# Kernel tuning notes

Measured on AMD Instinct MI355X. Metric: run time of the kernel, lower is better.

The kernel has to match this reference:

```python
"""Hybrid decoder layer: a macaron pair of half-step SwiGLU FFNs around a Griffin-style
gated parallel merge of two causal token mixers sharing one normalised input and one
combined input projection:
  (A) LongNet-style dilated sliding-window attention, three head groups with
      (window, dilation) = (128,1), (512,4), (2048,16), partial rotary (first quarter of
      each head, theta 500000), group outputs merged by their softmax denominators;
  (B) RWKV-7 time mixing (token shift, data-dependent decay, in-context learning rate,
      vector-valued delta-rule state update, per-head group norm, bonus term, output gate).
Each branch is projected to D_MODEL, multiplied by a per-channel sigmoid gate computed
from the normalised input, summed, and passed through one output projection.

Input  x: (BATCH, SEQ, D_MODEL) float32 residual stream (all other inputs are weights).
Output  : (BATCH, SEQ, D_MODEL), after DEPTH layers and a final RMSNorm.
"""
import jax
import jax.numpy as jnp
from jax import lax

D_MODEL = 1024
BATCH = 8
SEQ = 8192
DEPTH = 1

NORM_EPS = 1e-6
D_FF = 2816

ATTN_HEAD_DIM = 64
ATTN_HEADS_PER_GROUP = 4
ATTN_GROUPS = ((128, 1), (512, 4), (2048, 16))
N_ATTN_GROUPS = 3
ATTN_WIDTH = N_ATTN_GROUPS * ATTN_HEADS_PER_GROUP * ATTN_HEAD_DIM
ATTN_OUT_WIDTH = ATTN_HEADS_PER_GROUP * ATTN_HEAD_DIM
ROPE_THETA = 500000.0
ROPE_DIM = ATTN_HEAD_DIM // 4

RWKV_HEAD_DIM = 64
RWKV_WIDTH = D_MODEL
RWKV_HEADS = RWKV_WIDTH // RWKV_HEAD_DIM
DECAY_LORA = 64
ICLR_LORA = 64
GATE_LORA = 160
RWKV_GN_EPS = 64e-5
RWKV_STREAM = 3 * RWKV_WIDTH + DECAY_LORA + ICLR_LORA + GATE_LORA

IN_COLS = 3 * ATTN_WIDTH + RWKV_STREAM + 2 * D_MODEL


def rms_norm(x, gain):
    xf = x.astype(jnp.float32)
    y = xf * lax.rsqrt(jnp.mean(xf * xf, axis=-1, keepdims=True) + NORM_EPS)
    return (y * gain.astype(jnp.float32)).astype(x.dtype)


def swiglu(h, w_gate, w_up, w_down):
    return (jax.nn.silu(h @ w_gate) * (h @ w_up)) @ w_down


def partial_rope(x, positions):
    half = ROPE_DIM // 2
    inv_freq = jnp.power(ROPE_THETA, -jnp.arange(half, dtype=jnp.float32) * (2.0 / ROPE_DIM))
    ang = positions.astype(jnp.float32)[:, None] * inv_freq[None, :]
    cos = jnp.cos(ang)[None, :, None, :]
    sin = jnp.sin(ang)[None, :, None, :]
    xr = x[..., :ROPE_DIM].astype(jnp.float32)
    x1, x2 = xr[..., :half], xr[..., half:]
    rot = jnp.concatenate([x1 * cos - x2 * sin, x2 * cos + x1 * sin], axis=-1).astype(x.dtype)
    return jnp.concatenate([rot, x[..., ROPE_DIM:]], axis=-1)


def dilated_group(q, k, v, window, dilation):
    '''Causal dilated sliding window: query t attends t, t-d, ..., t-window.
    q, k, v: (B, S, H, Dh). Keys are gathered by stride: the sequence is split into
    `dilation` residue classes, each a subsequence where the pattern is a plain band of
    n = window // dilation previous elements plus self, swept in banded query blocks of n.
    Returns unnormalised output (B,S,H,Dh), row max (B,S,H), denominator (B,S,H), float32.'''
    B, S, H, Dh = q.shape
    n = window // dilation
    L = S // dilation
    nb = -(-L // n)
    Lp = nb * n

    def to_sub(t):
        t = t.reshape(B, L, dilation, H, Dh).transpose(0, 2, 3, 1, 4)
        t = jnp.pad(t, ((0, 0), (0, 0), (0, 0), (0, Lp - L), (0, 0)))
        return t.reshape(B, dilation, H, nb, n, Dh)

    def with_prev(t):
        prev = jnp.pad(t, ((0, 0), (0, 0), (0, 0), (1, 0), (0, 0), (0, 0)))[:, :, :, :-1]
        return jnp.concatenate([prev, t], axis=4)

    def from_sub(t):
        t = t.reshape(B, dilation, H, Lp, t.shape[-1])[:, :, :, :L]
        return t.transpose(0, 3, 1, 2, 4).reshape(B, S, H, t.shape[-1])

    qb = to_sub(q)
    kw = with_prev(to_sub(k))
    vw = with_prev(to_sub(v))
    s = jnp.einsum('brhiqd,brhikd->brhiqk', qb, kw, preferred_element_type=jnp.float32)
    qi = jnp.arange(n)[:, None]
    ki = jnp.arange(2 * n)[None, :]
    rel = qi + n - ki
    band = (rel >= 0) & (rel <= n)
    blk = jnp.arange(nb)[:, None, None]
    valid = band[None] & ((blk > 0) | (ki[None] >= n))
    s = jnp.where(valid, s, -jnp.inf)
    m = jnp.max(s, axis=-1)
    p = jnp.exp(s - m[..., None])
    l = jnp.sum(p, axis=-1)
    acc = jnp.einsum('brhiqk,brhikd->brhiqd', p, vw.astype(jnp.float32))
    return from_sub(acc), from_sub(m[..., None])[..., 0], from_sub(l[..., None])[..., 0]


def dilated_attention(qkv, positions):
    B, S, _ = qkv.shape
    G, Hg, Dh = N_ATTN_GROUPS, ATTN_HEADS_PER_GROUP, ATTN_HEAD_DIM
    q, k, v = jnp.split(qkv, 3, axis=-1)
    q = partial_rope(q.reshape(B, S, G * Hg, Dh), positions) * (Dh ** -0.5)
    k = partial_rope(k.reshape(B, S, G * Hg, Dh), positions)
    v = v.reshape(B, S, G * Hg, Dh)
    accs, ms, ls = [], [], []
    for g, (window, dilation) in enumerate(ATTN_GROUPS):
        sl = slice(g * Hg, (g + 1) * Hg)
        acc, m, l = dilated_group(q[:, :, sl], k[:, :, sl], v[:, :, sl], window, dilation)
        accs.append(acc)
        ms.append(m)
        ls.append(l)
    m_all = jnp.stack(ms)
    c = jnp.exp(m_all - jnp.max(m_all, axis=0))
    num = jnp.sum(c[..., None] * jnp.stack(accs), axis=0)
    den = jnp.sum(c * jnp.stack(ls), axis=0)
    out = (num / den[..., None]).astype(qkv.dtype)
    return out.reshape(B, S, Hg * Dh)


def token_shift(z, mu):
    prev = jnp.pad(z, ((0, 0), (1, 0), (0, 0)))[:, :-1]
    return z + (prev - z) * mu


def wkv7_scan(r, w, k, v, a, b):
    '''RWKV-7 recurrence per head, state S (B,H,Nv,Nk):
    S_t = S_{t-1} diag(w_t) + (S_{t-1} a_t) b_t^T + v_t k_t^T ;  y_t = S_t r_t.
    Inputs (B,S,H,N) float32; returns (B,S,H,N).'''
    B, S, H, N = r.shape

    def step(state, inp):
        r_t, w_t, k_t, v_t, a_t, b_t = inp
        sa = jnp.einsum('bhvk,bhk->bhv', state, a_t)
        state = (state * w_t[:, :, None, :] + sa[..., None] * b_t[:, :, None, :]
                 + v_t[..., None] * k_t[:, :, None, :])
        return state, jnp.einsum('bhvk,bhk->bhv', state, r_t)

    xs = tuple(jnp.moveaxis(t.astype(jnp.float32), 1, 0) for t in (r, w, k, v, a, b))
    _, ys = lax.scan(step, jnp.zeros((B, H, N, N), jnp.float32), xs)
    return jnp.moveaxis(ys, 0, 1)


def rwkv7_time_mix(z, w0, w2, a0, a2, g2, k_k, k_a, r_k, ln_w, ln_b, w_out):
    B, S, _ = z.shape
    RW, H, N = RWKV_WIDTH, RWKV_HEADS, RWKV_HEAD_DIM
    o1, o2, o3 = RW, 2 * RW, 3 * RW
    o4, o5 = o3 + DECAY_LORA, o3 + DECAY_LORA + ICLR_LORA
    r, k, v = z[..., :o1], z[..., o1:o2], z[..., o2:o3]
    zw, za, zg = z[..., o3:o4], z[..., o4:o5], z[..., o5:]
    logw = -jax.nn.softplus(-(w0 + jnp.tanh(zw) @ w2)) - 0.5
    decay = jnp.exp(-jnp.exp(logw.astype(jnp.float32)))
    a = jax.nn.sigmoid(a0 + za @ a2)
    g = jax.nn.sigmoid(zg) @ g2
    kk = (k * k_k).astype(jnp.float32).reshape(B, S, H, N)
    kk = kk / jnp.maximum(jnp.sqrt(jnp.sum(kk * kk, axis=-1, keepdims=True)), 1e-12)
    k = k * (1.0 + (a - 1.0) * k_a)
    rh = r.reshape(B, S, H, N).astype(jnp.float32)
    kh = k.reshape(B, S, H, N).astype(jnp.float32)
    vh = v.reshape(B, S, H, N).astype(jnp.float32)
    ah = a.reshape(B, S, H, N).astype(jnp.float32)
    y = wkv7_scan(rh, decay.reshape(B, S, H, N), kh, vh, -kk, kk * ah)
    mu = jnp.mean(y, axis=-1, keepdims=True)
    var = jnp.mean(jnp.square(y - mu), axis=-1, keepdims=True)
    yn = ((y - mu) * lax.rsqrt(var + RWKV_GN_EPS)).reshape(B, S, RW)
    yn = yn * ln_w.astype(jnp.float32) + ln_b.astype(jnp.float32)
    bonus = (jnp.sum(rh * kh * r_k.astype(jnp.float32), axis=-1, keepdims=True) * vh).reshape(B, S, RW)
    return ((yn + bonus) * g.astype(jnp.float32)).astype(z.dtype) @ w_out


def hybrid_mixer(h, positions, w_in, gate_bias, attn_w_up, rwkv_mu, rwkv_w0, rwkv_w2, rwkv_a0,
                 rwkv_a2, rwkv_g2, rwkv_k_k, rwkv_k_a, rwkv_r_k, rwkv_ln_w, rwkv_ln_b,
                 rwkv_w_out, w_o):
    proj = h @ w_in
    aw, rs = 3 * ATTN_WIDTH, RWKV_STREAM
    gates = jax.nn.sigmoid(proj[..., aw + rs:] + gate_bias)
    y_attn = dilated_attention(proj[..., :aw], positions) @ attn_w_up
    y_rwkv = rwkv7_time_mix(token_shift(proj[..., aw:aw + rs], rwkv_mu), rwkv_w0, rwkv_w2,
                            rwkv_a0, rwkv_a2, rwkv_g2, rwkv_k_k, rwkv_k_a, rwkv_r_k,
                            rwkv_ln_w, rwkv_ln_b, rwkv_w_out)
    merged = gates[..., :D_MODEL] * y_attn + gates[..., D_MODEL:] * y_rwkv
    return merged @ w_o


def setup_inputs(seed: int = 0) -> dict:
    key = jax.random.key(seed)
    ks = iter(jax.random.split(key, 40))
    f32 = jnp.float32

    def nrm(shape, scale):
        return jax.random.normal(next(ks), shape, f32) * scale

    def gain(shape):
        return 1.0 + 0.05 * jax.random.normal(next(ks), shape, f32)

    L, D, F = DEPTH, D_MODEL, D_FF
    RW, H, N = RWKV_WIDTH, RWKV_HEADS, RWKV_HEAD_DIM
    return {
        'x': nrm((BATCH, SEQ, D), 1.0),
        'ffn1_norm': gain((L, D)),
        'ffn1_w_gate': nrm((L, D, F), D ** -0.5),
        'ffn1_w_up': nrm((L, D, F), D ** -0.5),
        'ffn1_w_down': nrm((L, F, D), F ** -0.5),
        'mix_norm': gain((L, D)),
        'w_in': nrm((L, D, IN_COLS), D ** -0.5),
        'gate_bias': nrm((L, 2 * D), 0.1),
        'attn_w_up': nrm((L, ATTN_OUT_WIDTH, D), ATTN_OUT_WIDTH ** -0.5),
        'rwkv_mu': jax.random.uniform(next(ks), (L, RWKV_STREAM), f32),
        'rwkv_w0': jax.random.uniform(next(ks), (L, RW), f32, -6.0, -1.0),
        'rwkv_w2': nrm((L, DECAY_LORA, RW), 0.1 * DECAY_LORA ** -0.5),
        'rwkv_a0': nrm((L, RW), 0.1),
        'rwkv_a2': nrm((L, ICLR_LORA, RW), 0.1 * ICLR_LORA ** -0.5),
        'rwkv_g2': nrm((L, GATE_LORA, RW), GATE_LORA ** -0.5),
        'rwkv_k_k': 0.85 + 0.05 * jax.random.normal(next(ks), (L, RW), f32),
        'rwkv_k_a': gain((L, RW)),
        'rwkv_r_k': nrm((L, H, N), 0.1),
        'rwkv_ln_w': gain((L, RW)),
        'rwkv_ln_b': nrm((L, RW), 0.02),
        'rwkv_w_out': nrm((L, RW, D), RW ** -0.5),
        'w_o': nrm((L, D, D), D ** -0.5),
        'ffn2_norm': gain((L, D)),
        'ffn2_w_gate': nrm((L, D, F), D ** -0.5),
        'ffn2_w_up': nrm((L, D, F), D ** -0.5),
        'ffn2_w_down': nrm((L, F, D), F ** -0.5),
        'final_norm': gain((D,)),
    }


def reference(x, ffn1_norm, ffn1_w_gate, ffn1_w_up, ffn1_w_down, mix_norm, w_in, gate_bias,
              attn_w_up, rwkv_mu, rwkv_w0, rwkv_w2, rwkv_a0, rwkv_a2, rwkv_g2, rwkv_k_k,
              rwkv_k_a, rwkv_r_k, rwkv_ln_w, rwkv_ln_b, rwkv_w_out, w_o, ffn2_norm,
              ffn2_w_gate, ffn2_w_up, ffn2_w_down, final_norm):
    positions = jnp.arange(x.shape[1], dtype=jnp.int32)
    for layer in range(DEPTH):
        x = x + 0.5 * swiglu(rms_norm(x, ffn1_norm[layer]), ffn1_w_gate[layer],
                             ffn1_w_up[layer], ffn1_w_down[layer])
        x = x + hybrid_mixer(rms_norm(x, mix_norm[layer]), positions, w_in[layer],
                             gate_bias[layer], attn_w_up[layer], rwkv_mu[layer],
                             rwkv_w0[layer], rwkv_w2[layer], rwkv_a0[layer], rwkv_a2[layer],
                             rwkv_g2[layer], rwkv_k_k[layer], rwkv_k_a[layer],
                             rwkv_r_k[layer], rwkv_ln_w[layer], rwkv_ln_b[layer],
                             rwkv_w_out[layer], w_o[layer])
        x = x + 0.5 * swiglu(rms_norm(x, ffn2_norm[layer]), ffn2_w_gate[layer],
                             ffn2_w_up[layer], ffn2_w_down[layer])
    return rms_norm(x, final_norm)
```

## Files before the change

kernel.hip:

```cpp
#include <hip/hip_runtime.h>
#include <hip/hip_cooperative_groups.h>
#include <cstdio>
#include <cstdint>
namespace cg = cooperative_groups;

#ifndef MK_MULTI
#define MK_MULTI 0
#endif
#ifndef ATT_REP
#define ATT_REP 1
#endif
#ifndef PROBE_MASK
#define PROBE_MASK 0u
#endif

__device__ __forceinline__ int lane_id_fresh() { int l; asm volatile("v_mbcnt_lo_u32_b32 %0, -1, 0\n\tv_mbcnt_hi_u32_b32 %0, -1, %0" : "=v"(l)); return l; }
#define KTID(wv) ((wv) * 64 + lane_id_fresh())
namespace pg8 {
#define PG8_LAS __attribute__((address_space(3)))
typedef unsigned short bf16_t;
typedef short bf16x8 __attribute__((ext_vector_type(8)));
typedef float f32x4 __attribute__((ext_vector_type(4)));
typedef unsigned u32x4 __attribute__((ext_vector_type(4)));
constexpr int BM = 256, BK = 64, HALF = 128, HTB = HALF * BK * 2, STAGE_BYTES = 8 * HTB, NXCD = 8, WGM = 8;

__host__ __device__ __forceinline__ int lds_byte(int r, int c) { const int st = (r >> 4) * 2 + (c >> 5), rr = r & 15, cc = c & 31, ob = rr * 64 + cc * 2; return st * 1024 + (ob ^ (((ob >> 9) & 1) << 5)); }
__host__ __device__ __forceinline__ void stage_rc(int b, int& R, int& C) { const int st = b / 1024, sb = b % 1024, swz = sb ^ (((sb >> 9) & 1) << 5); R = (st >> 1) * 16 + swz / 64; C = (st & 1) * 32 + (swz % 64) / 2; }
__host__ __device__ __forceinline__ int perm32(int rho) { const int n = rho >> 4, i = rho & 15; return 8 * (i >> 2) + 4 * n + (i & 3); }

struct Unit { int pm, pn; };
struct Gemm { const bf16_t* A; const bf16_t* Bt; int M, N, K, lda, ldb; };

struct StaticOrder {
    int nM, nN, nwg, G, c;
    __host__ __device__ void init(int M, int N, int G_, int c_) { nM = M / BM; nN = N / BM; nwg = nM * nN; G = G_; c = c_; }
    __host__ __device__ bool next(int i, Unit& u) const {
        const long L = (long)i * G + c; if (L >= nwg) return false;
        int wgid = (int)L; { const int q = nwg / NXCD, r = nwg % NXCD, xcd = wgid % NXCD, off = wgid / NXCD; wgid = (xcd < r ? xcd * (q + 1) : r * (q + 1) + (xcd - r) * q) + off; }
        const int nig = WGM * nN, gid = wgid / nig, fm = gid * WGM, gsz = (nM - fm) < WGM ? (nM - fm) : WGM;
        u.pm = fm + ((wgid % nig) % gsz); u.pn = (wgid % nig) / gsz; return true;
    }
};

__device__ __forceinline__ unsigned cvt_pk_bf16(float lo, float hi) { unsigned r; asm volatile("v_cvt_pk_bf16_f32 %0, %1, %2" : "=v"(r) : "v"(lo), "v"(hi)); return r; }

template <class Op> struct EpiOp {
    Op op;
    __device__ __forceinline__ void operator()(const f32x4 (&acc)[2][2][4][2], const Unit& u, int wr, int wc, int fr, int fq) const {
#pragma unroll
        for (int ai = 0; ai < 2; ++ai)
#pragma unroll
            for (int m = 0; m < 4; ++m) {
                const int row = u.pm * BM + ai * HALF + wr * 64 + m * 16 + fr;
                op(acc[ai][0][m][0], acc[ai][0][m][1], acc[ai][1][m][0], acc[ai][1][m][1], row, u.pn, wc, fq);
                asm volatile("" ::: "memory");
            }
    }
};

template <class Epi, class Sched>
__device__ __forceinline__ void gemm_phase(PG8_LAS unsigned char* lds, const Gemm g, const Sched& S, const Epi& E, const int wv) {
    int tid_ = KTID(wv);
    const int tid = tid_, wid = __builtin_amdgcn_readfirstlane(tid >> 6), lane = tid & 63, wr = wid >> 2, wc = wid & 3, fr = lane & 15, fq = lane >> 4;
    const int K = g.K, nt = K / BK;
    unsigned voffA[2], voffB[2];
#pragma unroll
    for (int i = 0; i < 2; ++i) { int R, C; stage_rc(tid * 16 + i * 8192, R, C); const int Rb = (R & ~31) + perm32(R & 31);
        voffA[i] = (unsigned)(R * g.lda + C) * 2u; voffB[i] = (unsigned)(Rb * g.ldb + C) * 2u; }
    const size_t kstep = (size_t)(BK * 2);
    const size_t hstepA = (size_t)HALF * g.lda * 2, hstepB = (size_t)HALF * g.ldb * 2;
    const size_t tstepA = 2 * hstepA, tstepB = 2 * hstepB;
    const unsigned ldsw = (unsigned)wid * 1024u;
    const int aoff = lds_byte(wr * 64 + fr, fq * 8), boff = lds_byte(wc * 32 + fr, fq * 8);
#define PG8_SA(b, h) (((b) * 2 + (h)) * HTB)
#define PG8_SB(b, h) ((4 + (b) * 2 + (h)) * HTB)
#define PG8_STAGE(bufoff, gbase, voff) do { _Pragma("unroll") for (int _i = 0; _i < 2; ++_i) \
        __builtin_amdgcn_global_load_lds((const unsigned*)((const char*)(gbase) + (voff)[_i]), (PG8_LAS unsigned*)(lds + (bufoff) + ldsw + _i * 8192), 16, 0, 0); } while (0)
#define PG8_LDA(dst, b, h) do { _Pragma("unroll") for (int m = 0; m < 4; ++m) _Pragma("unroll") for (int k = 0; k < 2; ++k) dst[m][k] = *(const PG8_LAS bf16x8*)(lds + PG8_SA(b, h) + aoff + m * 2048 + k * 1024); } while (0)
#define PG8_LDB(dst, b, h) do { _Pragma("unroll") for (int n = 0; n < 2; ++n) _Pragma("unroll") for (int k = 0; k < 2; ++k) dst[n][k] = *(const PG8_LAS bf16x8*)(lds + PG8_SB(b, h) + boff + n * 2048 + k * 1024); } while (0)
#define PG8_MMA(ai, bj, At, Bt) do { __builtin_amdgcn_s_setprio(1); _Pragma("unroll") for (int m = 0; m < 4; ++m) _Pragma("unroll") for (int n = 0; n < 2; ++n) _Pragma("unroll") for (int k = 0; k < 2; ++k) \
        acc[ai][bj][m][n] = __builtin_amdgcn_mfma_f32_16x16x32_bf16(Bt[n][k], At[m][k], acc[ai][bj][m][n], 0, 0, 0); __builtin_amdgcn_s_setprio(0); } while (0)
#define PG8_WAIT_V(n) asm volatile("s_waitcnt vmcnt(" #n ")" ::: "memory")
#define PG8_WAIT_L(n) asm volatile("s_waitcnt lgkmcnt(" #n ")" ::: "memory")
#define PG8_BAR __builtin_amdgcn_s_barrier()
#define PG8_SCHED __builtin_amdgcn_sched_barrier(0)
    Unit cur, nxt; int ui = 0;
    if (!S.next(0, cur)) return;
    f32x4 acc[2][2][4][2];
#pragma unroll
    for (int a = 0; a < 2; ++a)
#pragma unroll
        for (int b = 0; b < 2; ++b)
#pragma unroll
            for (int m = 0; m < 4; ++m)
#pragma unroll
                for (int n = 0; n < 2; ++n) acc[a][b][m][n] = (f32x4){0.f, 0.f, 0.f, 0.f};
    bf16x8 At[4][2], B0[2][2], B1[2][2];
    const char* cA = (const char*)g.A + (size_t)cur.pm * tstepA; const char* cB = (const char*)g.Bt + (size_t)cur.pn * tstepB;
    PG8_STAGE(PG8_SB(0, 0), cB, voffB); PG8_STAGE(PG8_SB(0, 1), cB + hstepB, voffB); PG8_STAGE(PG8_SA(0, 0), cA, voffA); PG8_STAGE(PG8_SA(0, 1), cA + hstepA, voffA);
    if (wr == 1) PG8_BAR;
    PG8_WAIT_V(2); PG8_BAR;
    PG8_STAGE(PG8_SB(1, 0), cB + kstep, voffB); PG8_STAGE(PG8_SA(1, 0), cA + kstep, voffA); PG8_STAGE(PG8_SB(1, 1), cB + hstepB + kstep, voffB);
    PG8_WAIT_V(6); PG8_BAR;
    for (;;) {
        const bool has_next = S.next(ui + 1, nxt);
        const char* nA = has_next ? (const char*)g.A + (size_t)nxt.pm * tstepA : cA; const char* nB = has_next ? (const char*)g.Bt + (size_t)nxt.pn * tstepB : cB;
        for (int t = 0; t < nt; t += 2) {
            const bool last = (t == nt - 2);
            const char* a1 = cA + (size_t)(t + 1) * kstep;
            const char* a2 = last ? nA : cA + (size_t)(t + 2) * kstep; const char* b2 = last ? nB : cB + (size_t)(t + 2) * kstep;
            const char* a3 = a2 + kstep; const char* b3 = b2 + kstep;
            PG8_LDB(B0, 0, 0); PG8_LDB(B1, 0, 1); PG8_SCHED; PG8_LDA(At, 0, 0); PG8_STAGE(PG8_SA(1, 1), a1 + hstepA, voffA);
            PG8_WAIT_V(8); PG8_WAIT_L(0); PG8_BAR; PG8_MMA(0, 0, At, B0); PG8_MMA(0, 1, At, B1); PG8_BAR; PG8_SCHED;
            PG8_LDA(At, 0, 1); PG8_STAGE(PG8_SB(0, 0), b2, voffB); PG8_STAGE(PG8_SB(0, 1), b2 + hstepB, voffB); PG8_STAGE(PG8_SA(0, 0), a2, voffA);
            PG8_WAIT_V(8); PG8_WAIT_L(0); PG8_BAR; PG8_MMA(1, 0, At, B0); PG8_MMA(1, 1, At, B1); PG8_BAR; PG8_SCHED;
            PG8_LDB(B0, 1, 0); PG8_LDB(B1, 1, 1); PG8_SCHED; PG8_LDA(At, 1, 0); PG8_STAGE(PG8_SA(0, 1), a2 + hstepA, voffA);
            PG8_WAIT_V(8); PG8_WAIT_L(0); PG8_BAR; PG8_MMA(0, 0, At, B0); PG8_MMA(0, 1, At, B1); PG8_BAR; PG8_SCHED;
            PG8_LDA(At, 1, 1); PG8_STAGE(PG8_SB(1, 0), b3, voffB); PG8_STAGE(PG8_SB(1, 1), b3 + hstepB, voffB); PG8_STAGE(PG8_SA(1, 0), a3, voffA);
            PG8_WAIT_V(8); PG8_WAIT_L(0); PG8_BAR; PG8_MMA(1, 0, At, B0); PG8_MMA(1, 1, At, B1); PG8_BAR; PG8_SCHED;
        }
        if (wr == 0) PG8_BAR;
        { const int le_ = lane_id_fresh(); E(acc, cur, wr, wc, le_ & 15, le_ >> 4); }
        if (!has_next) break;
#pragma unroll
        for (int a = 0; a < 2; ++a)
#pragma unroll
            for (int b = 0; b < 2; ++b)
#pragma unroll
                for (int m = 0; m < 4; ++m)
#pragma unroll
                    for (int n = 0; n < 2; ++n) acc[a][b][m][n] = (f32x4){0.f, 0.f, 0.f, 0.f};
        cur = nxt; cA = nA; cB = nB; ++ui;
        if (wr == 1) PG8_BAR;
    }
    PG8_WAIT_V(0);
    PG8_BAR;
#undef PG8_SA
#undef PG8_SB
#undef PG8_STAGE
#undef PG8_LDA
#undef PG8_LDB
#undef PG8_MMA
#undef PG8_WAIT_V
#undef PG8_WAIT_L
#undef PG8_BAR
#undef PG8_SCHED
}
}

using pg8::bf16_t; using pg8::f32x4; using pg8::u32x4; using pg8::bf16x8;
typedef unsigned u32x2 __attribute__((ext_vector_type(2)));
#define LAS __attribute__((address_space(3)))

constexpr int BATCH = 8, SEQ = 8192, D = 1024, FF = 2816, M = BATCH * SEQ;
constexpr int AW = 768, RS = 3360, INC = 7712;
constexpr int LAW = 384;
constexpr int NWAVES = 8, NT = 512;
constexpr float NORM_EPS = 1e-6f, GN_EPS = 64e-5f;

constexpr size_t MiB = 1u << 20;
constexpr size_t WS_WGU1 = 1 * MiB;
constexpr size_t WS_WD1 = WS_WGU1 + 11 * MiB;
constexpr size_t WS_WGU2 = WS_WD1 + 5 * MiB + MiB / 2;
constexpr size_t WS_WD2 = WS_WGU2 + 11 * MiB;
constexpr size_t WS_WIN = WS_WD2 + 5 * MiB + MiB / 2;
constexpr size_t WS_WUP = WS_WIN + 15 * MiB + MiB / 2;
constexpr size_t WS_WOUT = WS_WUP + MiB / 2;
constexpr size_t WS_WO = WS_WOUT + 2 * MiB;
constexpr size_t WS_LW = WS_WO + 2 * MiB;
constexpr size_t WS_LA2 = WS_LW + MiB / 4;
constexpr size_t WS_LG = WS_LA2 + MiB / 4;
constexpr size_t WS_ROPE = WS_LG + MiB / 2;
static_assert(WS_ROPE + MiB / 2 <= 56 * MiB, "weights region");
constexpr size_t WS_LA = 56 * MiB;
constexpr size_t WS_HALO = 104 * MiB;
constexpr size_t WS_HALOLA = 104 * MiB;
constexpr size_t WS_BC = 111 * MiB;
constexpr size_t WS_LSE = 115 * MiB;
constexpr size_t WS_BRKR = 118 * MiB;
constexpr size_t WS_SS1 = 118 * MiB, WS_SS2 = WS_SS1 + MiB;
constexpr size_t CH = 128 * MiB;
constexpr size_t WS_C0 = 128 * MiB;
#define WS_C(i) (WS_C0 + (size_t)(i) * CH)
constexpr size_t WS_END = 1024 * MiB;
constexpr int LDS_BYTES = 147456;

__device__ __forceinline__ float bf2f(unsigned short h) { return __uint_as_float(((unsigned)h) << 16); }
__device__ __forceinline__ float bflo(unsigned w) { return __uint_as_float(w << 16); }
__device__ __forceinline__ float bfhi(unsigned w) { return __uint_as_float(w & 0xffff0000u); }
__device__ __forceinline__ unsigned pk2(float lo, float hi) { return pg8::cvt_pk_bf16(lo, hi); }
__device__ __forceinline__ void unpack8(const u32x4 w, float (&f)[8]) { f[0] = bflo(w.x); f[1] = bfhi(w.x); f[2] = bflo(w.y); f[3] = bfhi(w.y); f[4] = bflo(w.z); f[5] = bfhi(w.z); f[6] = bflo(w.w); f[7] = bfhi(w.w); }
__device__ __forceinline__ u32x4 pack8(const float (&f)[8]) { u32x4 w; w.x = pk2(f[0], f[1]); w.y = pk2(f[2], f[3]); w.z = pk2(f[4], f[5]); w.w = pk2(f[6], f[7]); return w; }
__device__ __forceinline__ float sigm(float x) { return __builtin_amdgcn_rcpf(1.f + __expf(-x)); }
__device__ __forceinline__ float wave_sum(float v) {
#pragma unroll
    for (int o = 1; o < 64; o <<= 1) v += __shfl_xor(v, o);
    return v;
}

__device__ __forceinline__ float row_rs(const float* ss, int row) { return rsqrtf(ss[row] * (1.f / D) + NORM_EPS); }
struct OpGateUp {
    bf16_t* H; const float* ss;
    __device__ __forceinline__ void operator()(const f32x4 g0_, const f32x4 g1_, const f32x4 u0_, const f32x4 u1_, int row, int pn, int wc, int fq) const {
        const int col = pn * 128 + wc * 32 + 8 * fq; float o[8];
        const float sc = ss ? row_rs(ss, row) : 1.f; const f32x4 g0 = g0_ * sc, g1 = g1_ * sc, u0 = u0_ * sc, u1 = u1_ * sc;
#pragma unroll
        for (int i = 0; i < 4; ++i) { o[i] = g0[i] * sigm(g0[i]) * u0[i]; o[4 + i] = g1[i] * sigm(g1[i]) * u1[i]; }
        *(u32x4*)(H + (size_t)row * FF + col) = pack8(o);
    }
};
struct OpStoreBf16 {
    bf16_t* O; int ld; float scale;
    __device__ __forceinline__ void operator()(const f32x4 a0, const f32x4 a1, const f32x4 b0, const f32x4 b1, int row, int pn, int wc, int fq) const {
        const int col = pn * 256 + wc * 32 + 8 * fq; float o[8];
#pragma unroll
        for (int i = 0; i < 4; ++i) { o[i] = a0[i] * scale; o[4 + i] = a1[i] * scale; }
        *(u32x4*)(O + (size_t)row * ld + col) = pack8(o);
#pragma unroll
        for (int i = 0; i < 4; ++i) { o[i] = b0[i] * scale; o[4 + i] = b1[i] * scale; }
        *(u32x4*)(O + (size_t)row * ld + col + 128) = pack8(o);
    }
};
struct OpRes {
    const float* base; const bf16_t* dlt; float* out; float scale; bf16_t* dout; bf16_t* xg; const float* gain; float* ss;
    __device__ __forceinline__ float half(const f32x4 a0, const f32x4 a1, size_t off, int col) const {
        const float sc_ = scale; f32x4 r0, r1;
#pragma unroll
        for (int i = 0; i < 4; ++i) { r0[i] = a0[i] * sc_; r1[i] = a1[i] * sc_; }
        if (dout) { u32x4 w; w.x = pk2(r0[0], r0[1]); w.y = pk2(r0[2], r0[3]); w.z = pk2(r1[0], r1[1]); w.w = pk2(r1[2], r1[3]); *(u32x4*)(dout + off) = w; }
        if (base) { r0 += *(const f32x4*)(base + off); r1 += *(const f32x4*)(base + off + 4); }
        if (dlt) { float d[8]; unpack8(*(const u32x4*)(dlt + off), d); r0 += (f32x4){d[0], d[1], d[2], d[3]}; r1 += (f32x4){d[4], d[5], d[6], d[7]}; }
        if (out) { *(f32x4*)(out + off) = r0; *(f32x4*)(out + off + 4) = r1; }
        float q = 0.f;
        if (xg) { const f32x4 g0 = *(const f32x4*)(gain + col), g1 = *(const f32x4*)(gain + col + 4); const f32x4 y0 = r0 * g0, y1 = r1 * g1;
            u32x4 w; w.x = pk2(y0[0], y0[1]); w.y = pk2(y0[2], y0[3]); w.z = pk2(y1[0], y1[1]); w.w = pk2(y1[2], y1[3]); *(u32x4*)(xg + off) = w;
            q = (r0[0] * r0[0] + r0[1] * r0[1]) + (r0[2] * r0[2] + r0[3] * r0[3]) + (r1[0] * r1[0] + r1[1] * r1[1]) + (r1[2] * r1[2] + r1[3] * r1[3]); }
        return q;
    }
    __device__ __forceinline__ void operator()(const f32x4 a0, const f32x4 a1, const f32x4 b0, const f32x4 b1, int row, int pn, int wc, int fq) const {
        const int col = pn * 256 + wc * 32 + 8 * fq; const size_t off = (size_t)row * D + col;
        float q = half(a0, a1, off, col) + half(b0, b1, off + 128, col + 128);
        if (xg) { q += __shfl_xor(q, 16); q += __shfl_xor(q, 32); if (fq == 0) atomicAdd(ss + row, q); }
    }
};
struct OpAttnQKV {
    bf16_t* q; bf16_t* k; bf16_t* v; const float* rope; const float* ss;
    __device__ __forceinline__ void half(const f32x4 a0, const f32x4 a1, bf16_t* dst, int row, int wc, int fq, int which) const {
        float o[8];
#pragma unroll
        for (int i = 0; i < 4; ++i) { o[i] = a0[i]; o[4 + i] = a1[i]; }
        if (which < 2 && (wc & 1) == 0) {
            float p[8];
#pragma unroll
            for (int i = 0; i < 8; ++i) p[i] = __shfl_xor(o[i], 16);
            if (fq < 2) {
                const float* cs = rope + (size_t)(row & (SEQ - 1)) * 16;
                const f32x4 c0 = *(const f32x4*)(cs), c1 = *(const f32x4*)(cs + 4), s0 = *(const f32x4*)(cs + 8), s1 = *(const f32x4*)(cs + 12);
                const float sg = fq == 0 ? -1.f : 1.f;
#pragma unroll
                for (int i = 0; i < 4; ++i) { o[i] = o[i] * c0[i] + sg * p[i] * s0[i]; o[4 + i] = o[4 + i] * c1[i] + sg * p[4 + i] * s1[i]; }
            }
        }
        if (which == 0) {
#pragma unroll
            for (int i = 0; i < 8; ++i) o[i] *= 0.125f;
        }
        *(u32x4*)dst = pack8(o);
    }
    __device__ __forceinline__ void operator()(const f32x4 a0, const f32x4 a1, const f32x4 b0, const f32x4 b1, int row, int pn, int wc, int fq) const {
        const int which = pn / 3, col = (pn - which * 3) * 256 + wc * 32 + 8 * fq;
        bf16_t* base = q + (size_t)which * (CH / 2) + (size_t)row * AW + col;
        const float sc = row_rs(ss, row);
        half(a0 * sc, a1 * sc, base, row, wc, fq, which); half(b0 * sc, b1 * sc, base + 128, row, wc, fq, which);
    }
};
struct OpRwkvZ {
    bf16_t* r; bf16_t* k; bf16_t* v; bf16_t* la; const float* ss; bf16_t* halola;
    __device__ __forceinline__ void operator()(const f32x4 a0, const f32x4 a1, const f32x4 b0, const f32x4 b1, int row, int pn, int wc, int fq) const {
        float o0[8], o1[8]; const float sc = row_rs(ss, row);
#pragma unroll
        for (int i = 0; i < 4; ++i) { o0[i] = a0[i] * sc; o0[4 + i] = a1[i] * sc; o1[i] = b0[i] * sc; o1[4 + i] = b1[i] * sc; }
        const u32x4 w0 = pack8(o0), w1 = pack8(o1);
        const bool hrow = (row & 31) == 31;
        if (pn < 12) {
            const int s = pn >> 2, col = (pn & 3) * 256 + wc * 32 + 8 * fq;
            bf16_t* dst = r + (size_t)s * (CH / 2) + (size_t)row * D + col;
            *(u32x4*)dst = w0; *(u32x4*)(dst + 128) = w1;
        } else {
            const int col = (pn - 12) * 256 + wc * 32 + 8 * fq;
            if (col < 288) { *(u32x4*)(la + (size_t)row * LAW + col) = w0; if (hrow) *(u32x4*)(halola + (size_t)(row >> 5) * LAW + col) = w0; }
            if (col + 128 < 288) { *(u32x4*)(la + (size_t)row * LAW + col + 128) = w1; if (hrow) *(u32x4*)(halola + (size_t)(row >> 5) * LAW + col + 128) = w1; }
        }
    }
};
struct OpGates {
    bf16_t* ga; bf16_t* gr; const float* bias; const float* ss;
    __device__ __forceinline__ void operator()(const f32x4 a0, const f32x4 a1, const f32x4 b0, const f32x4 b1, int row, int pn, int wc, int fq) const {
        const int s = pn >> 2, col = (pn & 3) * 256 + wc * 32 + 8 * fq; const float* bp = bias + s * 1024 + col;
        bf16_t* dst = ga + (size_t)s * (CH / 2) + (size_t)row * D + col; float o[8]; const float sc = row_rs(ss, row);
        { const f32x4 c0 = *(const f32x4*)bp, c1 = *(const f32x4*)(bp + 4);
#pragma unroll
          for (int i = 0; i < 4; ++i) { o[i] = sigm(a0[i] * sc + c0[i]); o[4 + i] = sigm(a1[i] * sc + c1[i]); }
          *(u32x4*)dst = pack8(o); }
        { const f32x4 c0 = *(const f32x4*)(bp + 128), c1 = *(const f32x4*)(bp + 132);
#pragma unroll
          for (int i = 0; i < 4; ++i) { o[i] = sigm(b0[i] * sc + c0[i]); o[4 + i] = sigm(b1[i] * sc + c1[i]); }
          *(u32x4*)(dst + 128) = pack8(o); }
    }
};
template <int MODE> struct OpLora {
    bf16_t* O; const float* p0;
    __device__ __forceinline__ float f(float x) const { const float s = sigm(x); return MODE == 0 ? 1.f - __expf(-0.60653065971f * s) : s; }
    __device__ __forceinline__ void operator()(const f32x4 a0, const f32x4 a1, const f32x4 b0, const f32x4 b1, int row, int pn, int wc, int fq) const {
        const int col = pn * 256 + wc * 32 + 8 * fq; const float* bp = p0 + col; bf16_t* dst = O + (size_t)row * D + col; float o[8];
        { const f32x4 c0 = *(const f32x4*)bp, c1 = *(const f32x4*)(bp + 4);
#pragma unroll
          for (int i = 0; i < 4; ++i) { o[i] = f(a0[i] + c0[i]); o[4 + i] = f(a1[i] + c1[i]); }
          *(u32x4*)dst = pack8(o); }
        { const f32x4 c0 = *(const f32x4*)(bp + 128), c1 = *(const f32x4*)(bp + 132);
#pragma unroll
          for (int i = 0; i < 4; ++i) { o[i] = f(b0[i] + c0[i]); o[4 + i] = f(b1[i] + c1[i]); }
          *(u32x4*)(dst + 128) = pack8(o); }
    }
};
struct OpMerge {
    const bf16_t* ga; const bf16_t* ya; const bf16_t* gr; bf16_t* out;
    __device__ __forceinline__ void half(const f32x4 a0, const f32x4 a1, size_t off) const {
        float A[8], Y[8], R[8], o[8]; unpack8(*(const u32x4*)(ga + off), A); unpack8(*(const u32x4*)(ya + off), Y); unpack8(*(const u32x4*)(gr + off), R);
#pragma unroll
        for (int i = 0; i < 4; ++i) { o[i] = A[i] * Y[i] + R[i] * a0[i]; o[4 + i] = A[4 + i] * Y[4 + i] + R[4 + i] * a1[i]; }
        *(u32x4*)(out + off) = pack8(o);
    }
    __device__ __forceinline__ void operator()(const f32x4 a0, const f32x4 a1, const f32x4 b0, const f32x4 b1, int row, int pn, int wc, int fq) const {
        const size_t off = (size_t)row * D + pn * 256 + wc * 32 + 8 * fq;
        half(a0, a1, off); half(b0, b1, off + 128);
    }
};

struct Args {
    const float* in[27]; float* out; unsigned char* ws; int ph_lo, ph_hi;
};
enum { I_X = 0, I_F1N, I_F1G, I_F1U, I_F1D, I_MN, I_WIN, I_GB, I_AUP, I_MU, I_W0, I_W2, I_A0, I_A2, I_G2, I_KK, I_KA, I_RK, I_LNW, I_LNB, I_WOUT, I_WO, I_F2N, I_F2G, I_F2U, I_F2D, I_FN };

__device__ __forceinline__ void tr_job(const float* W0, const float* W1, int ldw, int Ksrc, bf16_t* WT, int ldt, int nrows, int mode, int coff, int climit,
                                       float* scr, int gw, int NGW, int lane) {
    const int nblk = nrows / 64, nitems = (ldt / 64) * nblk;
    for (int it = gw; it < nitems; it += NGW) {
        const int kb = it / nblk, nb = it % nblk, k0 = 64 * kb;
        const float* Wh[2]; int ch[2]; bool vh[2];
#pragma unroll
        for (int hh = 0; hh < 2; ++hh) {
            const int nb32 = 2 * nb + hh;
            if (mode == 0) { ch[hh] = coff + 32 * nb32; vh[hh] = ch[hh] < climit; Wh[hh] = W0; }
            else { const int tile = nb32 >> 3, j0 = (nb32 & 7) * 32; Wh[hh] = j0 < 128 ? W0 : W1; ch[hh] = tile * 128 + (j0 & 127); vh[hh] = true; }
        }
        const int r4 = lane >> 4, pc = lane & 15, hsel = pc >> 3;
        const float* Wsel = hsel ? Wh[1] : Wh[0]; const int csel = (hsel ? ch[1] : ch[0]) + (pc & 7) * 4; const bool vsel = hsel ? vh[1] : vh[0];
        f32x4 v[16];
#pragma unroll
        for (int i = 0; i < 16; ++i) { const int k = k0 + 4 * i + r4; v[i] = (vsel && k < Ksrc) ? *(const f32x4*)(Wsel + (size_t)k * ldw + csel) : (f32x4){0.f, 0.f, 0.f, 0.f}; }
#pragma unroll
        for (int i = 0; i < 16; ++i) { float* d = scr + (4 * i + r4) * 65 + pc * 4; d[0] = v[i].x; d[1] = v[i].y; d[2] = v[i].z; d[3] = v[i].w; }
        __builtin_amdgcn_s_waitcnt(0); asm volatile("" ::: "memory");
        const int c = lane & 7;
#pragma unroll
        for (int j = 0; j < 8; ++j) { const int n = (lane >> 3) + 8 * j; const float* sp = scr + (8 * c) * 65 + n;
            u32x4 o; o.x = pk2(sp[0 * 65], sp[1 * 65]); o.y = pk2(sp[2 * 65], sp[3 * 65]); o.z = pk2(sp[4 * 65], sp[5 * 65]); o.w = pk2(sp[6 * 65], sp[7 * 65]);
            *(u32x4*)(WT + (size_t)(64 * nb + n) * ldt + k0 + 8 * c) = o; }
        __builtin_amdgcn_s_waitcnt(0); asm volatile("" ::: "memory");
    }
}
__device__ __forceinline__ void norm_row(const float* xrow, const bf16_t* drow, const float* gain, bf16_t* orow, float* frow, int lane) {
    f32x4 v[4]; float s = 0.f;
#pragma unroll
    for (int j = 0; j < 4; ++j) {
        v[j] = *((const f32x4*)xrow + lane + 64 * j);
        if (drow) { const u32x2 w = *((const u32x2*)drow + lane + 64 * j); v[j] += (f32x4){bflo(w.x), bfhi(w.x), bflo(w.y), bfhi(w.y)}; }
        s += (v[j].x * v[j].x + v[j].y * v[j].y) + (v[j].z * v[j].z + v[j].w * v[j].w);
    }
    const float inv = rsqrtf(wave_sum(s) * (1.f / D) + NORM_EPS);
#pragma unroll
    for (int j = 0; j < 4; ++j) {
        const f32x4 gn = *((const f32x4*)gain + lane + 64 * j); const f32x4 o = v[j] * inv * gn;
        if (orow) { u32x2 w; w.x = pk2(o.x, o.y); w.y = pk2(o.z, o.w); *((u32x2*)orow + lane + 64 * j) = w; }
        else *((f32x4*)frow + lane + 64 * j) = o;
    }
}

struct AttnUnit { int b, h, g, hg, d, r, i; };
__device__ __forceinline__ AttnUnit attn_decode(int u) {
    AttnUnit a; const int rb = u & 63, bh = u >> 6; a.h = bh % 12; a.b = bh / 12; a.g = a.h >> 2; a.hg = a.h & 3;
    const int dsh = 2 * a.g, nb = 64 >> dsh; a.d = 1 << dsh; a.r = rb / nb; a.i = rb % nb; return a;
}
__device__ __forceinline__ void attn_phase(unsigned char* lds, const bf16_t* Q, const bf16_t* K, const bf16_t* V, bf16_t* Og, float* lse, int G, int bid, const int wv) {
    bf16_t* Ks = (bf16_t*)lds;
    bf16_t* Vt = (bf16_t*)(lds + 36864);
    int tid_ = KTID(wv);
    const int tid = tid_, w = tid >> 6, lane = tid & 63, fr = lane & 15, fq = lane >> 4;
    constexpr int NU = ATT_REP * BATCH * 12 * 64;
    u32x4 kreg[4], vreg[4];
#define ATT_LOADKV(uu) do { const AttnUnit n_ = attn_decode((uu) % (BATCH * 12 * 64)); const size_t br_ = (size_t)n_.b * SEQ; \
        _Pragma("unroll") for (int c_ = 0; c_ < 4; ++c_) { const int p_ = tid + 512 * c_; \
            { const int key_ = p_ >> 3, seg_ = p_ & 7, l_ = 128 * (n_.i - 1) + key_; kreg[c_] = (u32x4){0u, 0u, 0u, 0u}; \
              if (l_ >= 0) kreg[c_] = *(const u32x4*)(K + (br_ + (size_t)l_ * n_.d + n_.r) * AW + n_.h * 64 + seg_ * 8); } \
            { const int seg_ = p_ >> 8, key_ = p_ & 255, l_ = 128 * (n_.i - 1) + key_; vreg[c_] = (u32x4){0u, 0u, 0u, 0u}; \
              if (l_ >= 0) vreg[c_] = *(const u32x4*)(V + (br_ + (size_t)l_ * n_.d + n_.r) * AW + n_.h * 64 + seg_ * 8); } } } while (0)
    if (bid < NU) ATT_LOADKV(bid);
    for (int u_ = bid; u_ < NU; u_ += G) {
        const AttnUnit U = attn_decode(u_ % (BATCH * 12 * 64));
        const int h = U.h, g = U.g, hg = U.hg, d = U.d, r = U.r, i = U.i;
        const size_t brow = (size_t)U.b * SEQ;
        __syncthreads();
#pragma unroll
        for (int c = 0; c < 4; ++c) {
            const int p = tid + 512 * c;
            *(u32x4*)(Ks + (p >> 3) * 72 + (p & 7) * 8) = kreg[c];
            const u32x4 val = vreg[c];
            bf16_t* vp = Vt + ((p >> 8) * 8) * 264 + (p & 255);
            vp[0 * 264] = (bf16_t)(val.x & 0xffffu); vp[1 * 264] = (bf16_t)(val.x >> 16); vp[2 * 264] = (bf16_t)(val.y & 0xffffu); vp[3 * 264] = (bf16_t)(val.y >> 16);
            vp[4 * 264] = (bf16_t)(val.z & 0xffffu); vp[5 * 264] = (bf16_t)(val.z >> 16); vp[6 * 264] = (bf16_t)(val.w & 0xffffu); vp[7 * 264] = (bf16_t)(val.w >> 16);
        }
        const size_t rowq = brow + (size_t)(128 * i + 16 * w + fr) * d + r;
        bf16x8 qf[2];
#pragma unroll
        for (int ks = 0; ks < 2; ++ks) qf[ks] = *(const bf16x8*)(Q + rowq * AW + h * 64 + ks * 32 + fq * 8);
        if (u_ + G < NU) ATT_LOADKV(u_ + G);
        __syncthreads();
        f32x4 s[10];
#pragma unroll
        for (int tt = 0; tt < 10; ++tt) {
            const int T = w + tt, Tc = T < 16 ? T : 15;
            const bf16x8 k0 = *(const bf16x8*)(Ks + (16 * Tc + fr) * 72 + fq * 8), k1 = *(const bf16x8*)(Ks + (16 * Tc + fr) * 72 + 32 + fq * 8);
            f32x4 a = (f32x4){0.f, 0.f, 0.f, 0.f};
            a = __builtin_amdgcn_mfma_f32_16x16x32_bf16(k0, qf[0], a, 0, 0, 0);
            a = __builtin_amdgcn_mfma_f32_16x16x32_bf16(k1, qf[1], a, 0, 0, 0);
            s[tt] = a;
        }
        const int qi = 16 * w + fr; float mx = -INFINITY;
#pragma unroll
        for (int tt = 0; tt < 10; ++tt)
#pragma unroll
            for (int e = 0; e < 4; ++e) {
                const int ki = 16 * (w + tt) + 4 * fq + e;
                const bool valid = (ki >= qi) && (ki <= qi + 128) && (ki < 256) && (i > 0 || ki >= 128);
                s[tt][e] = valid ? s[tt][e] : -INFINITY; mx = fmaxf(mx, s[tt][e]);
            }
        mx = fmaxf(mx, __shfl_xor(mx, 16)); mx = fmaxf(mx, __shfl_xor(mx, 32));
        float l = 0.f;
#pragma unroll
        for (int tt = 0; tt < 10; ++tt)
#pragma unroll
            for (int e = 0; e < 4; ++e) { const float p = __expf(s[tt][e] - mx); s[tt][e] = p; l += p; }
        l += __shfl_xor(l, 16); l += __shfl_xor(l, 32);
        f32x4 o[4];
#pragma unroll
        for (int dt = 0; dt < 4; ++dt) o[dt] = (f32x4){0.f, 0.f, 0.f, 0.f};
#pragma unroll
        for (int s2 = 0; s2 < 5; ++s2) {
            const int T0 = w + 2 * s2, T1 = T0 + 1, T0c = T0 < 16 ? T0 : 15, T1c = T1 < 16 ? T1 : 15;
            union { bf16x8 v; unsigned u[4]; } pf;
            pf.u[0] = pk2(s[2 * s2][0], s[2 * s2][1]); pf.u[1] = pk2(s[2 * s2][2], s[2 * s2][3]);
            pf.u[2] = pk2(s[2 * s2 + 1][0], s[2 * s2 + 1][1]); pf.u[3] = pk2(s[2 * s2 + 1][2], s[2 * s2 + 1][3]);
#pragma unroll
            for (int dt = 0; dt < 4; ++dt) {
                union { bf16x8 v; u32x2 h[2]; } vf;
                vf.h[0] = *(const u32x2*)(Vt + (16 * dt + fr) * 264 + 16 * T0c + 4 * fq);
                vf.h[1] = *(const u32x2*)(Vt + (16 * dt + fr) * 264 + 16 * T1c + 4 * fq);
                o[dt] = __builtin_amdgcn_mfma_f32_16x16x32_bf16(vf.v, pf.v, o[dt], 0, 0, 0);
            }
        }
        const float il = 1.f / l;
        bf16_t* op = Og + ((size_t)g * M + rowq) * 256 + hg * 64 + 4 * fq;
#pragma unroll
        for (int dt = 0; dt < 4; ++dt) { u32x2 wv; wv.x = pk2(o[dt][0] * il, o[dt][1] * il); wv.y = pk2(o[dt][2] * il, o[dt][3] * il); *(u32x2*)(op + 16 * dt) = wv; }
        if (fq == 0) lse[((size_t)g * M + rowq) * 4 + hg] = mx + __logf(l);
    }
    __syncthreads();
}

template <int CTRL> __device__ __forceinline__ float dpp_f(float x) { return __builtin_bit_cast(float, __builtin_amdgcn_update_dpp(0, __builtin_bit_cast(int, x), CTRL, 0xf, 0xf, true)); }
__device__ __forceinline__ float row16_sum(float x) { x += dpp_f<0x128>(x); x += dpp_f<0x124>(x); x += dpp_f<0x122>(x); x += dpp_f<0x121>(x); return x; }
constexpr int TC = 32;
constexpr int SC_BUF = TC * 5 * 64 * 4;
constexpr int SC_V = TC * 32 * 4;
typedef float f32x2 __attribute__((ext_vector_type(2)));
struct ScanOps { f32x4 a0, a1, q0, q1, w0, w1, b0, b1, k0, k1; f32x2 bk; float v; };
__device__ __forceinline__ void scan_phase(unsigned char* lds, const bf16_t* Rz, const bf16_t* Wm, const bf16_t* Kz, const bf16_t* Vz, const bf16_t* Aa, const float* mu, const float* pkk, const float* pka, const float* prk, float* BCo, bf16_t* Y, int G, int bid, const int wv) {
    int tid_ = KTID(wv);
    const int tid = tid_, w = __builtin_amdgcn_readfirstlane(tid >> 6), lane = tid & 63, kq = lane & 15, rw = lane >> 4;
    float* const kb0 = (float*)lds; float* const vb0 = (float*)(lds + 2 * SC_BUF); float* const yb0 = (float*)(lds + 2 * SC_BUF + 2 * SC_V);
    float* const bb0 = (float*)(lds + 2 * SC_BUF + 4 * SC_V);
#define KB(bi) (kb0 + (bi) * (SC_BUF / 4))
#define VB(bi) (vb0 + (bi) * (SC_V / 4))
#define YB(bi) (yb0 + (bi) * (SC_V / 4))
#define BB(bi) (bb0 + (bi) * (TC * 2))
    constexpr int NCH = SEQ / TC;
    for (int u = bid; u < BATCH * 16 * 2; u += G) {
        const int half = u & 1, h = (u >> 1) & 15, b = u >> 5;
        const size_t row0 = (size_t)b * SEQ;
        __syncthreads();
        if (w >= 4) {
            const int ht = tid - 256, st = ht >> 3, sg = ht & 7;
            const size_t goff = (row0 + st) * D + h * 64 + sg * 8;
            const int lo = st * 320 + sg * 8;
            const bool hv = ht < 128;
            const size_t voff = (row0 + (ht >> 2)) * D + h * 64 + half * 32 + (ht & 3) * 8; const int lov = (ht >> 2) * 32 + (ht & 3) * 8;
            bf16_t* yo = Y + voff;
            float mur[8], muk[8], muv[8], kkp[8], kap[8], rkp[8];
#pragma unroll
            for (int i = 0; i < 8; ++i) { const int cc = h * 64 + sg * 8 + i; mur[i] = mu[cc]; muk[i] = mu[1024 + cc]; kkp[i] = pkk[cc]; kap[i] = pka[cc]; rkp[i] = prk[cc];
                muv[i] = mu[2048 + h * 64 + half * 32 + (ht & 3) * 8 + i]; }
            struct HReg { u32x4 rc, rp, kc, kp, om, aa, vc, vp; };
            HReg P, Q; P.vc = (u32x4){0u, 0u, 0u, 0u}; P.vp = P.vc; Q.vc = P.vc; Q.vp = P.vc;
            const u32x4 z4 = (u32x4){0u, 0u, 0u, 0u};
#define SC_ISSUE(X, c) do { const size_t o_ = (size_t)(c) * TC * D; const bool first_ = ((c) == 0 && st == 0); \
                X.rc = *(const u32x4*)(Rz + goff + o_); X.kc = *(const u32x4*)(Kz + goff + o_); X.om = *(const u32x4*)(Wm + goff + o_); X.aa = *(const u32x4*)(Aa + goff + o_); \
                X.rp = first_ ? z4 : *(const u32x4*)(Rz + goff + o_ - D); X.kp = first_ ? z4 : *(const u32x4*)(Kz + goff + o_ - D); \
                if (hv) { X.vc = *(const u32x4*)(Vz + voff + o_); X.vp = ((c) == 0 && ht < 4) ? z4 : *(const u32x4*)(Vz + voff + o_ - D); } } while (0)
#define SC_ST8(dst, f) do { *(f32x4*)(dst) = (f32x4){f[0], f[1], f[2], f[3]}; *(f32x4*)((dst) + 4) = (f32x4){f[4], f[5], f[6], f[7]}; } while (0)
#define SC_COMMIT(X, bi, c) do { float rc_[8], rp_[8], kc_[8], kp_[8], om_[8], av_[8]; float* kb_ = KB(bi) + lo; \
                unpack8(X.rc, rc_); unpack8(X.rp, rp_); unpack8(X.kc, kc_); unpack8(X.kp, kp_); unpack8(X.om, om_); unpack8(X.aa, av_); \
                float kk_[8], ko_[8], bo_[8], wr_[8]; float ss_ = 0.f, bs_ = 0.f, sbr_ = 0.f, skr_ = 0.f; \
                _Pragma("unroll") for (int i_ = 0; i_ < 8; ++i_) { const float r_ = rc_[i_] + (rp_[i_] - rc_[i_]) * mur[i_]; const float kz_ = kc_[i_] + (kp_[i_] - kc_[i_]) * muk[i_]; \
                    kk_[i_] = kz_ * kkp[i_]; ss_ += kk_[i_] * kk_[i_]; ko_[i_] = kz_ * (1.f + (av_[i_] - 1.f) * kap[i_]); bs_ += r_ * ko_[i_] * rkp[i_]; skr_ += ko_[i_] * r_; \
                    om_[i_] = 1.f - om_[i_]; wr_[i_] = om_[i_] * r_; rc_[i_] = r_; } \
                ss_ += dpp_f<0x141>(ss_); ss_ += dpp_f<0xB1>(ss_); ss_ += dpp_f<0x4E>(ss_); \
                const float inv_ = __builtin_amdgcn_rsqf(fmaxf(ss_, 1e-24f)); \
                _Pragma("unroll") for (int i_ = 0; i_ < 8; ++i_) { const float k2_ = kk_[i_] * inv_; bo_[i_] = k2_ * av_[i_]; sbr_ += bo_[i_] * rc_[i_]; kk_[i_] = -k2_; } \
                bs_ += dpp_f<0x141>(bs_); sbr_ += dpp_f<0x141>(sbr_); skr_ += dpp_f<0x141>(skr_); bs_ += dpp_f<0xB1>(bs_); sbr_ += dpp_f<0xB1>(sbr_); skr_ += dpp_f<0xB1>(skr_); \
                bs_ += dpp_f<0x4E>(bs_); sbr_ += dpp_f<0x4E>(sbr_); skr_ += dpp_f<0x4E>(skr_); \
                SC_ST8(kb_, kk_); SC_ST8(kb_ + 64, wr_); SC_ST8(kb_ + 128, om_); SC_ST8(kb_ + 192, bo_); SC_ST8(kb_ + 256, ko_); \
                if (sg == 0) { *(f32x2*)(BB(bi) + st * 2) = (f32x2){sbr_, skr_}; if (half == 0) BCo[(row0 + (size_t)(c) * TC + st) * 16 + h] = bs_; } \
                if (hv) { float vc_[8], vp_[8]; unpack8(X.vc, vc_); unpack8(X.vp, vp_); _Pragma("unroll") for (int i_ = 0; i_ < 8; ++i_) vc_[i_] += (vp_[i_] - vc_[i_]) * muv[i_]; float* d_ = VB(bi) + lov; SC_ST8(d_, vc_); } } while (0)
#define SC_YOUT(c) do { if (hv) { const float* yp_ = YB((c) & 1) + lov; const f32x4 y0_ = *(const f32x4*)yp_, y1_ = *(const f32x4*)(yp_ + 4); \
                u32x4 o_; o_.x = pk2(y0_.x, y0_.y); o_.y = pk2(y0_.z, y0_.w); o_.z = pk2(y1_.x, y1_.y); o_.w = pk2(y1_.z, y1_.w); *(u32x4*)(yo + (size_t)(c) * TC * D) = o_; } } while (0)
            SC_ISSUE(P, 0); SC_ISSUE(Q, 1); SC_COMMIT(P, 0, 0);
            __syncthreads();
            for (int c = 0; c < NCH; c += 2) {
                if (c + 2 < NCH) SC_ISSUE(P, c + 2);
                if (c > 0) SC_YOUT(c - 1);
                SC_COMMIT(Q, 1, c + 1);
                __syncthreads();
                if (c + 3 < NCH) SC_ISSUE(Q, c + 3);
                SC_YOUT(c);
                if (c + 2 < NCH) SC_COMMIT(P, 0, c + 2);
                __syncthreads();
            }
            SC_YOUT(NCH - 1);
        } else {
            const int kq8 = lane & 7, rowA = w * 8 + (lane >> 3);
            __syncthreads();
            f32x2 S0 = (f32x2){0.f, 0.f}, S1 = S0, S2 = S0, S3 = S0;
            for (int c = 0; c < NCH; ++c) {
                const int bi = c & 1;
                const float* kbp = KB(bi) + kq8 * 8; const float* vbp = VB(bi) + rowA; const float* bbp = BB(bi); float* ybp = YB(bi) + rowA;
#define SC_LOAD(dst, t) do { const float* q_ = kbp + (t) * 320; dst.a0 = *(const f32x4*)q_; dst.a1 = *(const f32x4*)(q_ + 4); dst.q0 = *(const f32x4*)(q_ + 64); dst.q1 = *(const f32x4*)(q_ + 68); \
                dst.w0 = *(const f32x4*)(q_ + 128); dst.w1 = *(const f32x4*)(q_ + 132); dst.b0 = *(const f32x4*)(q_ + 192); dst.b1 = *(const f32x4*)(q_ + 196); dst.k0 = *(const f32x4*)(q_ + 256); dst.k1 = *(const f32x4*)(q_ + 260); \
                dst.v = vbp[(t) * 32]; dst.bk = *(const f32x2*)(bbp + (t) * 2); } while (0)
#define LO2(V_) ((f32x2){(V_).x, (V_).y})
#define HI2(V_) ((f32x2){(V_).z, (V_).w})
                ScanOps o0, o1, o2; SC_LOAD(o0, 0); SC_LOAD(o1, 1);
                float yr = 0.f;
#pragma unroll
                for (int t = 0; t < TC; ++t) {
                    if (t + 2 < TC) SC_LOAD(o2, t + 2);
                    f32x2 pa = S0 * LO2(o0.a0), py = S0 * LO2(o0.q0);
                    pa = __builtin_elementwise_fma(S1, HI2(o0.a0), pa); py = __builtin_elementwise_fma(S1, HI2(o0.q0), py);
                    pa = __builtin_elementwise_fma(S2, LO2(o0.a1), pa); py = __builtin_elementwise_fma(S2, LO2(o0.q1), py);
                    pa = __builtin_elementwise_fma(S3, HI2(o0.a1), pa); py = __builtin_elementwise_fma(S3, HI2(o0.q1), py);
                    float sa = pa.x + pa.y, ys = py.x + py.y;
                    sa += dpp_f<0x141>(sa); ys += dpp_f<0x141>(ys);
                    sa += dpp_f<0xB1>(sa); ys += dpp_f<0xB1>(ys);
                    sa += dpp_f<0x4E>(sa); ys += dpp_f<0x4E>(ys);
                    const f32x2 sa2 = (f32x2){sa, sa}, v2 = (f32x2){o0.v, o0.v};
                    f32x2 t0 = LO2(o0.k0) * v2, t1 = HI2(o0.k0) * v2, t2 = LO2(o0.k1) * v2, t3 = HI2(o0.k1) * v2;
                    t0 = __builtin_elementwise_fma(LO2(o0.b0), sa2, t0); t1 = __builtin_elementwise_fma(HI2(o0.b0), sa2, t1);
                    t2 = __builtin_elementwise_fma(LO2(o0.b1), sa2, t2); t3 = __builtin_elementwise_fma(HI2(o0.b1), sa2, t3);
                    S0 = __builtin_elementwise_fma(S0, LO2(o0.w0), t0); S1 = __builtin_elementwise_fma(S1, HI2(o0.w0), t1);
                    S2 = __builtin_elementwise_fma(S2, LO2(o0.w1), t2); S3 = __builtin_elementwise_fma(S3, HI2(o0.w1), t3);
                    const float y = ys + sa * o0.bk.x + o0.v * o0.bk.y;
                    yr = (kq8 == (t & 7)) ? y : yr;
                    if ((t & 7) == 7) ybp[(t - 7 + kq8) * 32] = yr;
                    o0 = o1; o1 = o2;
                }
                __syncthreads();
            }
        }
    }
    __syncthreads();
}

#define RLX_AGENT __ATOMIC_RELAXED, __HIP_MEMORY_SCOPE_AGENT
#define XB_TMO      128
#define XB_XCNT(j)  (256  + 64 * (j))
#define XB_XSUB(j)  (1280 + 64 * (j))
#define XB_XGEN(j)  (2304 + 64 * (j))
#define XB_TOP      3328
#define XB_TOPGEN   3392
#define XCD_BAR_WORDS 3456
#define XB_SPIN_CAP (1u << 18)

__device__ __forceinline__ unsigned xb_ld(unsigned* p)              { return __hip_atomic_load(p, __ATOMIC_RELAXED, __HIP_MEMORY_SCOPE_AGENT); }
__device__ __forceinline__ unsigned xb_add(unsigned* p, unsigned v) { return __hip_atomic_fetch_add(p, v, __ATOMIC_RELAXED, __HIP_MEMORY_SCOPE_AGENT); }
__device__ __forceinline__ unsigned xb_xcc_id() { return (unsigned)__builtin_amdgcn_s_getreg((3 << 11) | 20) & 0xFu; }
#define XB_SPIN(cond, bar) do { unsigned _sp = 0; while (cond) { __builtin_amdgcn_s_sleep(1); \
    if ((++_sp & 255u) == 0u) { if (xb_ld(&(bar)[XB_TMO])) break; if (_sp > XB_SPIN_CAP) { atomicAdd(&(bar)[XB_TMO], 1u); break; } } } } while (0)

struct XcdBarrier {
    unsigned* bar; unsigned x;
    volatile LAS unsigned* st;
};

__device__ __forceinline__ XcdBarrier xcd_barrier_post(unsigned* bar, volatile LAS unsigned* st) {
    XcdBarrier b; b.bar = bar; b.x = xb_xcc_id(); b.st = st;
    if (threadIdx.x == 0) (void)xb_add(&bar[XB_XCNT(b.x)], 1u);
    return b;
}
__device__ __forceinline__ void xcd_barrier_complete(unsigned* bar, unsigned x, unsigned& nloc, unsigned& nx) {
    const unsigned G = gridDim.x * gridDim.y * gridDim.z;
    unsigned sum, cnt, mine, sp = 0u;
    for (;;) {
        sum = 0u; cnt = 0u; mine = 0u;
#pragma unroll
        for (unsigned j = 0; j < 16; ++j) { const unsigned c = xb_ld(&bar[XB_XCNT(j)]); sum += c; cnt += (c > 0u) ? 1u : 0u; mine = (j == x) ? c : mine; }
        if (sum == G) break;
        __builtin_amdgcn_s_sleep(1);
        if ((++sp & 255u) == 0u) { if (xb_ld(&bar[XB_TMO])) break; if (sp > XB_SPIN_CAP) { atomicAdd(&bar[XB_TMO], 1u); break; } }
    }
    nloc = mine > 0u ? mine : 1u; nx = cnt > 0u ? cnt : 1u;
}

__device__ __forceinline__ void xcd_barrier(const XcdBarrier& b, const int wv) {
    asm volatile("s_waitcnt vmcnt(0)" ::: "memory");
    __syncthreads();
    if (KTID(wv) == 0) {
        unsigned* bar = b.bar;
        __builtin_amdgcn_s_waitcnt(0);
        unsigned nloc = b.st[0], nx = b.st[1];
        if (nloc == 0u) { xcd_barrier_complete(bar, b.x, nloc, nx); b.st[0] = nloc; b.st[1] = nx; }
        const unsigned old = xb_add(&bar[XB_XSUB(b.x)], 1u);
        const unsigned gen = old / nloc;
        if (old + 1u == (gen + 1u) * nloc) {
            __builtin_amdgcn_fence(__ATOMIC_RELEASE, "agent");
            asm volatile("s_waitcnt vmcnt(0)" ::: "memory");
            const unsigned og = xb_add(&bar[XB_TOP], 1u);
            const unsigned tg = og / nx;
            if (og + 1u == (tg + 1u) * nx) xb_add(&bar[XB_TOPGEN], 1u);
            else XB_SPIN(xb_ld(&bar[XB_TOPGEN]) == tg, bar);
            __builtin_amdgcn_fence(__ATOMIC_ACQUIRE, "agent");
            xb_add(&bar[XB_XGEN(b.x)], 1u);
            asm volatile("s_waitcnt vmcnt(0)" ::: "memory");
        } else {
            XB_SPIN(xb_ld(&bar[XB_XGEN(b.x)]) == gen, bar);
            __builtin_amdgcn_fence(__ATOMIC_ACQUIRE, "agent");
            asm volatile("s_waitcnt vmcnt(0)" ::: "memory");
        }
    }
    __syncthreads();
}


__global__ void __launch_bounds__(NT, 2) mk_fwd(Args args) {
    extern __shared__ __attribute__((aligned(16))) unsigned char lds[];
    const int wv = __builtin_amdgcn_readfirstlane((int)threadIdx.x >> 6);
    const int G = gridDim.x, bid = blockIdx.x, NGW = G * NWAVES;
    PG8_LAS unsigned char* glds = (PG8_LAS unsigned char*)lds;
    typedef const __attribute__((address_space(4))) Args* ArgP;
#define PH_ARGS() ArgP ap = (ArgP)__builtin_amdgcn_kernarg_segment_ptr(); asm volatile("" : "+s"(ap)); unsigned char* const ws = ap->ws; (void)ws; \
    const int tid = KTID(wv), lane = tid & 63, wave = wv, gw = bid * NWAVES + wave; (void)lane; (void)gw
#define INP(i) (ap->in[i])
#define WB(off) ((bf16_t*)(ws + (off)))
#define CB(i) ((bf16_t*)(ws + WS_C(i)))
#define D1P ((bf16_t*)ap->out)
#define YSP ((bf16_t*)((unsigned char*)ap->out + CH))
#define X2P ((float*)(ws + WS_C(2)))
#define ATTOP CB(2)
#define OGP YSP
#if MK_MULTI
    const int lo = args.ph_lo, hi = args.ph_hi; int ph = 0;
#define SEAM() do { ++ph; } while (0)
#define SEAM0() SEAM()
#define IN() (lo <= ph && ph < hi)
#else
    cg::grid_group grid = cg::this_grid();
    unsigned* const barw = (unsigned*)args.ws;
    volatile LAS unsigned* const bst = (volatile LAS unsigned*)((LAS unsigned char*)lds + LDS_BYTES - 64);
    { const int t0 = KTID(wv); if (t0 < 2) bst[t0] = 0u; if (bid == 0) for (int i = t0; i < XCD_BAR_WORDS; i += NT) barw[i] = 0u; }
    __syncthreads();
#define XB_MAKE(xb_) XcdBarrier xb_; { ArgP ap_ = (ArgP)__builtin_amdgcn_kernarg_segment_ptr(); asm volatile("" : "+s"(ap_)); xb_.bar = (unsigned*)ap_->ws; xb_.x = xb_xcc_id(); \
        xb_.st = (volatile LAS unsigned*)((LAS unsigned char*)lds + LDS_BYTES - 64); }
#define SEAM0() do { __threadfence(); grid.sync(); XB_MAKE(xb0_); if (KTID(wv) == 0) (void)xb_add(&xb0_.bar[XB_XCNT(xb0_.x)], 1u); } while (0)
#define SEAM() do { XB_MAKE(xb1_); xcd_barrier(xb1_, wv); } while (0)
#define IN() true
#endif
#define PHASE(p) for (int rep_ = 0; IN() && rep_ < 1 + (int)((PROBE_MASK >> (p)) & 1u); ++rep_)

    PHASE(0) {
        PH_ARGS();
        float* scr = (float*)(lds + wave * 16896);
        tr_job(INP(I_F1G), INP(I_F1U), FF, D, WB(WS_WGU1), D, 2 * FF, 1, 0, 0, scr, gw, NGW, lane);
        tr_job(INP(I_F1D), nullptr, D, FF, WB(WS_WD1), FF, D, 0, 0, D, scr, gw, NGW, lane);
        tr_job(INP(I_F2G), INP(I_F2U), FF, D, WB(WS_WGU2), D, 2 * FF, 1, 0, 0, scr, gw, NGW, lane);
        tr_job(INP(I_F2D), nullptr, D, FF, WB(WS_WD2), FF, D, 0, 0, D, scr, gw, NGW, lane);
        tr_job(INP(I_WIN), nullptr, INC, D, WB(WS_WIN), D, 5888, 0, 0, 5664, scr, gw, NGW, lane);
        tr_job(INP(I_WIN), nullptr, INC, D, WB(WS_WIN) + (size_t)5888 * D, D, 2048, 0, 5664, INC, scr, gw, NGW, lane);
        tr_job(INP(I_AUP), nullptr, D, 256, WB(WS_WUP), 256, D, 0, 0, D, scr, gw, NGW, lane);
        tr_job(INP(I_WOUT), nullptr, D, D, WB(WS_WOUT), D, D, 0, 0, D, scr, gw, NGW, lane);
        tr_job(INP(I_WO), nullptr, D, D, WB(WS_WO), D, D, 0, 0, D, scr, gw, NGW, lane);
        tr_job(INP(I_W2), nullptr, D, 64, WB(WS_LW), 128, D, 0, 0, D, scr, gw, NGW, lane);
        tr_job(INP(I_A2), nullptr, D, 64, WB(WS_LA2), 128, D, 0, 0, D, scr, gw, NGW, lane);
        tr_job(INP(I_G2), nullptr, D, 160, WB(WS_LG), 256, D, 0, 0, D, scr, gw, NGW, lane);
        for (int i = bid * NT + tid; i < SEQ * 8; i += G * NT) {
            const int pos = i >> 3, j = i & 7;
            const float invf = powf(500000.0f, -(float)j * 0.125f);
            const float ang = (float)pos * invf;
            double rev = (double)ang * 0.15915494309189535; rev -= rint(rev);
            const float rf = (float)rev;
            ((float*)(ws + WS_ROPE))[pos * 16 + j] = __builtin_amdgcn_cosf(rf); ((float*)(ws + WS_ROPE))[pos * 16 + 8 + j] = __builtin_amdgcn_sinf(rf);
        }
        for (int m = gw; m < M; m += NGW) norm_row(INP(I_X) + (size_t)m * D, nullptr, INP(I_F1N), CB(0) + (size_t)m * D, nullptr, lane);
        for (int i = bid * NT + tid; i < M; i += G * NT) { ((float*)(ws + WS_SS1))[i] = 0.f; ((float*)(ws + WS_SS2))[i] = 0.f; }
    }
    SEAM0();
    PHASE(1) {
        PH_ARGS();
        pg8::Gemm g{CB(0), WB(WS_WGU1), M, 2 * FF, D, D, D}; pg8::StaticOrder S; S.init(M, 2 * FF, G, bid);
        pg8::EpiOp<OpGateUp> E{{CB(1), nullptr}};
        pg8::gemm_phase(glds, g, S, E, wv);
    }
    SEAM();
    PHASE(2) {
        PH_ARGS();
        pg8::Gemm g{CB(1), WB(WS_WD1), M, D, FF, FF, FF}; pg8::StaticOrder S; S.init(M, D, G, bid);
        pg8::EpiOp<OpRes> E{{INP(I_X), nullptr, nullptr, 0.5f, D1P, CB(0), INP(I_MN), ((float*)(ws + WS_SS1))}};
        pg8::gemm_phase(glds, g, S, E, wv);
    }
    SEAM();
    PHASE(4) {
        PH_ARGS();
        { pg8::Gemm g{CB(0), WB(WS_WIN), M, 2304, D, D, D}; pg8::StaticOrder S; S.init(M, 2304, G, bid);
          pg8::EpiOp<OpAttnQKV> E{{CB(1), CB(2), CB(3), ((float*)(ws + WS_ROPE)), ((float*)(ws + WS_SS1))}};
          pg8::gemm_phase(glds, g, S, E, wv); }
        { pg8::Gemm g{CB(0), WB(WS_WIN) + (size_t)2304 * D, M, 3584, D, D, D}; pg8::StaticOrder S; S.init(M, 3584, G, bid);
          pg8::EpiOp<OpRwkvZ> E{{CB(4), CB(5), CB(6), WB(WS_LA), ((float*)(ws + WS_SS1)), WB(WS_HALOLA)}};
          pg8::gemm_phase(glds, g, S, E, wv); }
    }
    SEAM();
    PHASE(5) {
        PH_ARGS(); attn_phase(lds, CB(1), CB(2), CB(3), OGP, (float*)(ws + WS_LSE), G, bid, wv);
        const float* mu = INP(I_MU) + 3072;
        for (int grp = gw; grp < M / 32; grp += NGW) {
            if (lane < 48) {
                const int c0 = lane * 8; bf16_t* base = WB(WS_LA) + (size_t)grp * 32 * LAW + c0;
                if (lane >= 36) { for (int rr = 0; rr < 32; ++rr) *(u32x4*)(base + (size_t)rr * LAW) = (u32x4){0u, 0u, 0u, 0u}; }
                else {
                    float mv[8];
#pragma unroll
                    for (int i = 0; i < 8; ++i) mv[i] = mu[c0 + i];
                    float prev[8];
                    if ((grp & 255) == 0) {
#pragma unroll
                        for (int i = 0; i < 8; ++i) prev[i] = 0.f; }
                    else unpack8(*(const u32x4*)(WB(WS_HALOLA) + (size_t)(grp - 1) * LAW + c0), prev);
                    for (int r8 = 0; r8 < 32; r8 += 8) {
                        u32x4 raw[8];
#pragma unroll
                        for (int j = 0; j < 8; ++j) raw[j] = *(const u32x4*)(base + (size_t)(r8 + j) * LAW);
#pragma unroll
                        for (int j = 0; j < 8; ++j) {
                            float cur[8], o[8]; unpack8(raw[j], cur);
#pragma unroll
                            for (int i = 0; i < 8; ++i) { const float z = cur[i] + (prev[i] - cur[i]) * mv[i];
                                o[i] = c0 < 64 ? (1.f - 2.f * __builtin_amdgcn_rcpf(1.f + __expf(2.f * z))) : (c0 < 128 ? z : sigm(z)); prev[i] = cur[i]; }
                            *(u32x4*)(base + (size_t)(r8 + j) * LAW) = pack8(o);
                        }
                    }
                }
            }
        }
    }
    SEAM();
    PHASE(7) {
        PH_ARGS();
        for (int it = gw; it < M / 2; it += NGW) {
            const int row = it * 2 + (lane >> 5), pc = lane & 31, hg = pc >> 3;
            const float l0 = ((float*)(ws + WS_LSE))[((size_t)0 * M + row) * 4 + hg], l1 = ((float*)(ws + WS_LSE))[((size_t)1 * M + row) * 4 + hg], l2 = ((float*)(ws + WS_LSE))[((size_t)2 * M + row) * 4 + hg];
            const float mx = fmaxf(l0, fmaxf(l1, l2)); float w0 = __expf(l0 - mx), w1 = __expf(l1 - mx), w2 = __expf(l2 - mx);
            const float iw = 1.f / (w0 + w1 + w2); w0 *= iw; w1 *= iw; w2 *= iw;
            float a[8], bb[8], c[8], o[8];
            unpack8(*(const u32x4*)(OGP + ((size_t)0 * M + row) * 256 + pc * 8), a); unpack8(*(const u32x4*)(OGP + ((size_t)1 * M + row) * 256 + pc * 8), bb);
            unpack8(*(const u32x4*)(OGP + ((size_t)2 * M + row) * 256 + pc * 8), c);
#pragma unroll
            for (int i = 0; i < 8; ++i) o[i] = w0 * a[i] + w1 * bb[i] + w2 * c[i];
            *(u32x4*)(ATTOP + (size_t)row * 256 + pc * 8) = pack8(o);
        }
        { pg8::Gemm g{WB(WS_LA), WB(WS_LW), M, D, 128, LAW, 128}; pg8::StaticOrder S; S.init(M, D, G, bid);
          pg8::EpiOp<OpLora<0>> E{{CB(1), INP(I_W0)}};
          pg8::gemm_phase(glds, g, S, E, wv); }
        { pg8::Gemm g{WB(WS_LA) + 64, WB(WS_LA2), M, D, 128, LAW, 128}; pg8::StaticOrder S; S.init(M, D, G, bid);
          pg8::EpiOp<OpLora<1>> E{{CB(3), INP(I_A0)}};
          pg8::gemm_phase(glds, g, S, E, wv); }
    }
    SEAM();
    PHASE(9) { PH_ARGS(); scan_phase(lds, CB(4), CB(1), CB(5), CB(6), CB(3), INP(I_MU), INP(I_KK), INP(I_KA), INP(I_RK), (float*)(ws + WS_BC), YSP, G, bid, wv); }
    SEAM();
    PHASE(10) {
        PH_ARGS();
        { pg8::Gemm g{WB(WS_LA) + 128, WB(WS_LG), M, D, 256, LAW, 256}; pg8::StaticOrder S; S.init(M, D, G, bid);
          pg8::EpiOp<OpStoreBf16> E{{CB(1), D, 1.0f}};
          pg8::gemm_phase(glds, g, S, E, wv); }
    }
    SEAM();
    PHASE(11) {
        PH_ARGS();
        const int r8 = lane >> 3, seg = lane & 7;
        for (int it = gw; it < (M / 8) * 16; it += NGW) {
            const int h = it & 15; const size_t row = (size_t)(it >> 4) * 8 + r8; const int c0 = h * 64 + seg * 8; const size_t off = row * D + c0;
            float yv[8], vv[8], gv[8], o[8];
            unpack8(*(const u32x4*)(YSP + off), yv); unpack8(*(const u32x4*)(CB(6) + off), vv); unpack8(*(const u32x4*)(CB(1) + off), gv);
            { float vp[8]; const u32x4 z4 = (u32x4){0u, 0u, 0u, 0u}; unpack8((row & (SEQ - 1)) == 0 ? z4 : *(const u32x4*)(CB(6) + off - D), vp);
#pragma unroll
              for (int i = 0; i < 8; ++i) vv[i] += (vp[i] - vv[i]) * INP(I_MU)[2048 + c0 + i]; }
            const float bc = ((float*)(ws + WS_BC))[row * 16 + h];
            float s = 0.f;
#pragma unroll
            for (int i = 0; i < 8; ++i) s += yv[i];
            s += __shfl_xor(s, 1); s += __shfl_xor(s, 2); s += __shfl_xor(s, 4);
            const float mean = s * (1.f / 64.f); float q = 0.f;
#pragma unroll
            for (int i = 0; i < 8; ++i) { yv[i] -= mean; q += yv[i] * yv[i]; }
            q += __shfl_xor(q, 1); q += __shfl_xor(q, 2); q += __shfl_xor(q, 4);
            const float rstd = rsqrtf(q * (1.f / 64.f) + GN_EPS);
#pragma unroll
            for (int i = 0; i < 8; ++i) o[i] = (yv[i] * rstd * INP(I_LNW)[c0 + i] + INP(I_LNB)[c0 + i] + bc * vv[i]) * gv[i];
            *(u32x4*)(CB(3) + off) = pack8(o);
        }
    }
    SEAM();
    PHASE(12) {
        PH_ARGS();
        { pg8::Gemm g{CB(0), WB(WS_WIN) + (size_t)5888 * D, M, 2048, D, D, D}; pg8::StaticOrder S; S.init(M, 2048, G, bid);
          pg8::EpiOp<OpGates> E{{CB(4), CB(5), INP(I_GB), ((float*)(ws + WS_SS1))}};
          pg8::gemm_phase(glds, g, S, E, wv); }
        { pg8::Gemm g{ATTOP, WB(WS_WUP), M, D, 256, 256, 256}; pg8::StaticOrder S; S.init(M, D, G, bid);
          pg8::EpiOp<OpStoreBf16> E{{CB(6), D, 1.0f}};
          pg8::gemm_phase(glds, g, S, E, wv); }
    }
    SEAM();
    PHASE(13) {
        PH_ARGS();
        pg8::Gemm g{CB(3), WB(WS_WOUT), M, D, D, D, D}; pg8::StaticOrder S; S.init(M, D, G, bid);
        pg8::EpiOp<OpMerge> E{{CB(4), CB(6), CB(5), CB(1)}};
        pg8::gemm_phase(glds, g, S, E, wv);
    }
    SEAM();
    PHASE(14) {
        PH_ARGS();
        pg8::Gemm g{CB(1), WB(WS_WO), M, D, D, D, D}; pg8::StaticOrder S; S.init(M, D, G, bid);
        pg8::EpiOp<OpRes> E{{INP(I_X), D1P, X2P, 1.0f, nullptr, CB(0), INP(I_F2N), ((float*)(ws + WS_SS2))}};
        pg8::gemm_phase(glds, g, S, E, wv);
    }
    SEAM();
    PHASE(16) {
        PH_ARGS();
        pg8::Gemm g{CB(0), WB(WS_WGU2), M, 2 * FF, D, D, D}; pg8::StaticOrder S; S.init(M, 2 * FF, G, bid);
        pg8::EpiOp<OpGateUp> E{{CB(4), ((float*)(ws + WS_SS2))}};
        pg8::gemm_phase(glds, g, S, E, wv);
    }
    SEAM();
    PHASE(17) {
        PH_ARGS();
        pg8::Gemm g{CB(4), WB(WS_WD2), M, D, FF, FF, FF}; pg8::StaticOrder S; S.init(M, D, G, bid);
        pg8::EpiOp<OpRes> E{{X2P, nullptr, ap->out, 0.5f, nullptr, nullptr, nullptr, nullptr}};
        pg8::gemm_phase(glds, g, S, E, wv);
    }
    SEAM();
    PHASE(18) {
        PH_ARGS();
        for (int m = gw; m < M; m += NGW) norm_row(ap->out + (size_t)m * D, nullptr, INP(I_FN), nullptr, ap->out + (size_t)m * D, lane);
    }
}
constexpr int N_PHASES = 19;

extern "C" void kernel_launch(void* const* d_in, const int* in_sizes, int n_in, void* d_out, int out_size, void* d_ws, size_t ws_size, hipStream_t stream) {
    static int grid = 0;
    if (grid == 0) {
        if (n_in != 27 || in_sizes[0] != M * D || out_size != M * D || ws_size < WS_END) { fprintf(stderr, "kernel_launch: unexpected shapes (n_in %d, in0 %d, out %d, ws %zu)\n", n_in, n_in > 0 ? in_sizes[0] : -1, out_size, ws_size); grid = -1; return; }
        int dev = 0, cus = 0, per_cu = 0;
        hipGetDevice(&dev); hipDeviceGetAttribute(&cus, hipDeviceAttributeMultiprocessorCount, dev);
        if (hipFuncSetAttribute((const void*)mk_fwd, hipFuncAttributeMaxDynamicSharedMemorySize, LDS_BYTES) != hipSuccess) { fprintf(stderr, "kernel_launch: hipFuncSetAttribute failed\n"); grid = -1; return; }
        if (hipOccupancyMaxActiveBlocksPerMultiprocessor(&per_cu, (const void*)mk_fwd, NT, LDS_BYTES) != hipSuccess || per_cu < 1) { fprintf(stderr, "kernel_launch: occupancy query says %d\n", per_cu); per_cu = 1; }
        (void)hipGetLastError();
        grid = cus;
    }
    if (grid < 0) return;
    Args a{};
    for (int i = 0; i < 27; ++i) a.in[i] = (const float*)d_in[i];
    a.out = (float*)d_out; a.ws = (unsigned char*)d_ws;
#if MK_MULTI
    for (int p = 0; p < N_PHASES; ++p) { a.ph_lo = p; a.ph_hi = p + 1; hipLaunchKernelGGL(mk_fwd, dim3(grid), dim3(NT), LDS_BYTES, stream, a); }
#else
    a.ph_lo = 0; a.ph_hi = N_PHASES;
    void* kargs[] = {&a};
    hipError_t e = hipLaunchCooperativeKernel((const void*)mk_fwd, dim3(grid), dim3(NT), kargs, LDS_BYTES, stream);
    if (e != hipSuccess) fprintf(stderr, "kernel_launch: cooperative launch failed: %s (grid %d)\n", hipGetErrorString(e), grid);
#endif
}
```

Before: 5.816 ms.

## Fold norm gains into weights, quantize gates to 8-bit, fuse LoRA into scan, restructure attention

Several independent changes land together. RMSNorm gains are folded into the transposed weights so epilogues skip the gain multiply and store the raw residual. The sigmoid merge gates are stored as 8-bit fixed point instead of bf16 to cut gate traffic. The decay and ICLR LoRA GEMMs are removed as separate phases and folded into the scan phase, with workspace buffers remapped and one seam dropped. The attention unit gains double-buffered K/V/Q prefetch with a trimmed tile count, and a two-rows-per-wave norm helper replaces the single-row one. The 8-bit gates lose precision relative to bf16.

```diff
diff --git a/kernel.hip b/kernel.hip
--- a/kernel.hip
+++ b/kernel.hip
@@ -232,7 +232,7 @@
         if (dlt) { float d[8]; unpack8(*(const u32x4*)(dlt + off), d); r0 += (f32x4){d[0], d[1], d[2], d[3]}; r1 += (f32x4){d[4], d[5], d[6], d[7]}; }
         if (out) { *(f32x4*)(out + off) = r0; *(f32x4*)(out + off + 4) = r1; }
         float q = 0.f;
-        if (xg) { const f32x4 g0 = *(const f32x4*)(gain + col), g1 = *(const f32x4*)(gain + col + 4); const f32x4 y0 = r0 * g0, y1 = r1 * g1;
+        if (xg) { f32x4 y0 = r0, y1 = r1; if (gain) { y0 *= *(const f32x4*)(gain + col); y1 *= *(const f32x4*)(gain + col + 4); }
             u32x4 w; w.x = pk2(y0[0], y0[1]); w.y = pk2(y0[2], y0[3]); w.z = pk2(y1[0], y1[1]); w.w = pk2(y1[2], y1[3]); *(u32x4*)(xg + off) = w;
             q = (r0[0] * r0[0] + r0[1] * r0[1]) + (r0[2] * r0[2] + r0[3] * r0[3]) + (r1[0] * r1[0] + r1[1] * r1[1]) + (r1[2] * r1[2] + r1[3] * r1[3]); }
         return q;
@@ -294,18 +294,17 @@
     }
 };
 struct OpGates {
-    bf16_t* ga; bf16_t* gr; const float* bias; const float* ss;
+    unsigned char* g8; const float* bias; const float* ss;
+    __device__ __forceinline__ u32x2 q8(const f32x4 a0, const f32x4 a1, const float* bp, float sc) const {
+        const f32x4 c0 = *(const f32x4*)bp, c1 = *(const f32x4*)(bp + 4); unsigned b[8];
+#pragma unroll
+        for (int i = 0; i < 4; ++i) { b[i] = (unsigned)(sigm(a0[i] * sc + c0[i]) * 255.f + 0.5f); b[4 + i] = (unsigned)(sigm(a1[i] * sc + c1[i]) * 255.f + 0.5f); }
+        u32x2 w; w.x = b[0] | (b[1] << 8) | (b[2] << 16) | (b[3] << 24); w.y = b[4] | (b[5] << 8) | (b[6] << 16) | (b[7] << 24); return w;
+    }
     __device__ __forceinline__ void operator()(const f32x4 a0, const f32x4 a1, const f32x4 b0, const f32x4 b1, int row, int pn, int wc, int fq) const {
         const int s = pn >> 2, col = (pn & 3) * 256 + wc * 32 + 8 * fq; const float* bp = bias + s * 1024 + col;
-        bf16_t* dst = ga + (size_t)s * (CH / 2) + (size_t)row * D + col; float o[8]; const float sc = row_rs(ss, row);
-        { const f32x4 c0 = *(const f32x4*)bp, c1 = *(const f32x4*)(bp + 4);
-#pragma unroll
-          for (int i = 0; i < 4; ++i) { o[i] = sigm(a0[i] * sc + c0[i]); o[4 + i] = sigm(a1[i] * sc + c1[i]); }
-          *(u32x4*)dst = pack8(o); }
-        { const f32x4 c0 = *(const f32x4*)(bp + 128), c1 = *(const f32x4*)(bp + 132);
-#pragma unroll
-          for (int i = 0; i < 4; ++i) { o[i] = sigm(b0[i] * sc + c0[i]); o[4 + i] = sigm(b1[i] * sc + c1[i]); }
-          *(u32x4*)(dst + 128) = pack8(o); }
+        unsigned char* dst = g8 + (size_t)s * ((size_t)M * D) + (size_t)row * D + col; const float sc = row_rs(ss, row);
+        *(u32x2*)dst = q8(a0, a1, bp, sc); *(u32x2*)(dst + 128) = q8(b0, b1, bp + 128, sc);
     }
 };
 template <int MODE> struct OpLora {
@@ -324,11 +323,17 @@
     }
 };
 struct OpMerge {
-    const bf16_t* ga; const bf16_t* ya; const bf16_t* gr; bf16_t* out;
+    const unsigned char* g8; const bf16_t* ya; bf16_t* out;
     __device__ __forceinline__ void half(const f32x4 a0, const f32x4 a1, size_t off) const {
-        float A[8], Y[8], R[8], o[8]; unpack8(*(const u32x4*)(ga + off), A); unpack8(*(const u32x4*)(ya + off), Y); unpack8(*(const u32x4*)(gr + off), R);
-#pragma unroll
-        for (int i = 0; i < 4; ++i) { o[i] = A[i] * Y[i] + R[i] * a0[i]; o[4 + i] = A[4 + i] * Y[4 + i] + R[4 + i] * a1[i]; }
+        const u32x2 ga = *(const u32x2*)(g8 + off), gr = *(const u32x2*)(g8 + (size_t)M * D + off);
+        float Y[8], o[8]; unpack8(*(const u32x4*)(ya + off), Y);
+        const float k = 1.f / 255.f;
+#pragma unroll
+        for (int i = 0; i < 4; ++i) {
+            const float A0 = (float)((ga.x >> (8 * i)) & 0xffu) * k, A1 = (float)((ga.y >> (8 * i)) & 0xffu) * k;
+            const float R0 = (float)((gr.x >> (8 * i)) & 0xffu) * k, R1 = (float)((gr.y >> (8 * i)) & 0xffu) * k;
+            o[i] = A0 * Y[i] + R0 * a0[i]; o[4 + i] = A1 * Y[4 + i] + R1 * a1[i];
+        }
         *(u32x4*)(out + off) = pack8(o);
     }
     __device__ __forceinline__ void operator()(const f32x4 a0, const f32x4 a1, const f32x4 b0, const f32x4 b1, int row, int pn, int wc, int fq) const {
@@ -343,7 +348,7 @@
 enum { I_X = 0, I_F1N, I_F1G, I_F1U, I_F1D, I_MN, I_WIN, I_GB, I_AUP, I_MU, I_W0, I_W2, I_A0, I_A2, I_G2, I_KK, I_KA, I_RK, I_LNW, I_LNB, I_WOUT, I_WO, I_F2N, I_F2G, I_F2U, I_F2D, I_FN };
 
 __device__ __forceinline__ void tr_job(const float* W0, const float* W1, int ldw, int Ksrc, bf16_t* WT, int ldt, int nrows, int mode, int coff, int climit,
-                                       float* scr, int gw, int NGW, int lane) {
+                                       float* scr, int gw, int NGW, int lane, const float* ksc = nullptr) {
     const int nblk = nrows / 64, nitems = (ldt / 64) * nblk;
     for (int it = gw; it < nitems; it += NGW) {
         const int kb = it / nblk, nb = it % nblk, k0 = 64 * kb;
@@ -358,7 +363,7 @@
         const float* Wsel = hsel ? Wh[1] : Wh[0]; const int csel = (hsel ? ch[1] : ch[0]) + (pc & 7) * 4; const bool vsel = hsel ? vh[1] : vh[0];
         f32x4 v[16];
 #pragma unroll
-        for (int i = 0; i < 16; ++i) { const int k = k0 + 4 * i + r4; v[i] = (vsel && k < Ksrc) ? *(const f32x4*)(Wsel + (size_t)k * ldw + csel) : (f32x4){0.f, 0.f, 0.f, 0.f}; }
+        for (int i = 0; i < 16; ++i) { const int k = k0 + 4 * i + r4; v[i] = (vsel && k < Ksrc) ? *(const f32x4*)(Wsel + (size_t)k * ldw + csel) : (f32x4){0.f, 0.f, 0.f, 0.f}; if (ksc && k < Ksrc) v[i] *= ksc[k]; }
 #pragma unroll
         for (int i = 0; i < 16; ++i) { float* d = scr + (4 * i + r4) * 65 + pc * 4; d[0] = v[i].x; d[1] = v[i].y; d[2] = v[i].z; d[3] = v[i].w; }
         __builtin_amdgcn_s_waitcnt(0); asm volatile("" ::: "memory");
@@ -387,10 +392,83 @@
     }
 }
 
+__device__ __forceinline__ void norm_row2(const float* xb, const float* gain, bf16_t* ob, float* fb, int m0, int m1, int lane) {
+    f32x4 v0[4], v1[4]; float s0 = 0.f, s1 = 0.f; const bool two = m1 < M;
+#pragma unroll
+    for (int j = 0; j < 4; ++j) { v0[j] = *((const f32x4*)(xb + (size_t)m0 * D) + lane + 64 * j); v1[j] = two ? *((const f32x4*)(xb + (size_t)m1 * D) + lane + 64 * j) : (f32x4){0.f, 0.f, 0.f, 0.f}; }
+#pragma unroll
+    for (int j = 0; j < 4; ++j) { s0 += (v0[j].x * v0[j].x + v0[j].y * v0[j].y) + (v0[j].z * v0[j].z + v0[j].w * v0[j].w); s1 += (v1[j].x * v1[j].x + v1[j].y * v1[j].y) + (v1[j].z * v1[j].z + v1[j].w * v1[j].w); }
+#pragma unroll
+    for (int o = 1; o < 64; o <<= 1) { s0 += __shfl_xor(s0, o); s1 += __shfl_xor(s1, o); }
+    const float i0 = rsqrtf(s0 * (1.f / D) + NORM_EPS), i1 = rsqrtf(s1 * (1.f / D) + NORM_EPS);
+#pragma unroll
+    for (int j = 0; j < 4; ++j) {
+        const f32x4 gn = *((const f32x4*)gain + lane + 64 * j); const f32x4 o0 = v0[j] * i0 * gn, o1 = v1[j] * i1 * gn;
+        if (ob) { u32x2 w0; w0.x = pk2(o0.x, o0.y); w0.y = pk2(o0.z, o0.w); *((u32x2*)(ob + (size_t)m0 * D) + lane + 64 * j) = w0;
+                  if (two) { u32x2 w1; w1.x = pk2(o1.x, o1.y); w1.y = pk2(o1.z, o1.w); *((u32x2*)(ob + (size_t)m1 * D) + lane + 64 * j) = w1; } }
+        else { *((f32x4*)(fb + (size_t)m0 * D) + lane + 64 * j) = o0; if (two) *((f32x4*)(fb + (size_t)m1 * D) + lane + 64 * j) = o1; }
+    }
+}
 struct AttnUnit { int b, h, g, hg, d, r, i; };
 __device__ __forceinline__ AttnUnit attn_decode(int u) {
     AttnUnit a; const int rb = u & 63, bh = u >> 6; a.h = bh % 12; a.b = bh / 12; a.g = a.h >> 2; a.hg = a.h & 3;
     const int dsh = 2 * a.g, nb = 64 >> dsh; a.d = 1 << dsh; a.r = rb / nb; a.i = rb % nb; return a;
+}
+__device__ __forceinline__ void attn_unit_compute(const bf16_t* Ks, const bf16_t* Vt, const bf16x8 (&qf)[2], bf16_t* Og, float* lse, const size_t rowq, const int g, const int hg, const int i, const int w, const int fr, const int fq) {
+        f32x4 s[9];
+#pragma unroll
+        for (int tt = 0; tt < 9; ++tt) {
+            const int T = w + tt;
+            f32x4 a = (f32x4){0.f, 0.f, 0.f, 0.f};
+            if (i > 0 || T >= 8) {
+                const bf16x8 k0 = *(const bf16x8*)(Ks + (16 * T + fr) * 72 + fq * 8), k1 = *(const bf16x8*)(Ks + (16 * T + fr) * 72 + 32 + fq * 8);
+                a = __builtin_amdgcn_mfma_f32_16x16x32_bf16(k0, qf[0], a, 0, 0, 0);
+                a = __builtin_amdgcn_mfma_f32_16x16x32_bf16(k1, qf[1], a, 0, 0, 0);
+            }
+            s[tt] = a;
+        }
+        const int le = 4 * fq - fr; float mx = -INFINITY;
+#pragma unroll
+        for (int tt = 0; tt < 9; ++tt) {
+            const bool tile_ok = (i > 0) || (w + tt >= 8);
+#pragma unroll
+            for (int e = 0; e < 4; ++e) {
+                bool valid = tile_ok;
+                if (tt == 0) valid = valid && (le + e >= 0);
+                if (tt == 8) valid = valid && (le + e <= 0);
+                s[tt][e] = valid ? s[tt][e] : -INFINITY; mx = fmaxf(mx, s[tt][e]);
+            }
+        }
+        mx = fmaxf(mx, __shfl_xor(mx, 16)); mx = fmaxf(mx, __shfl_xor(mx, 32));
+        float l = 0.f;
+#pragma unroll
+        for (int tt = 0; tt < 9; ++tt)
+#pragma unroll
+            for (int e = 0; e < 4; ++e) { const float p = __expf(s[tt][e] - mx); s[tt][e] = p; l += p; }
+        l += __shfl_xor(l, 16); l += __shfl_xor(l, 32);
+        f32x4 o[4];
+#pragma unroll
+        for (int dt = 0; dt < 4; ++dt) o[dt] = (f32x4){0.f, 0.f, 0.f, 0.f};
+#pragma unroll
+        for (int s2 = 0; s2 < 5; ++s2) {
+            const int T0 = w + 2 * s2, T1 = s2 < 4 ? T0 + 1 : T0;
+            if (i == 0 && s2 < 4 && T1 < 8) continue;
+            union { bf16x8 v; unsigned u[4]; } pf;
+            pf.u[0] = pk2(s[2 * s2][0], s[2 * s2][1]); pf.u[1] = pk2(s[2 * s2][2], s[2 * s2][3]);
+            if (s2 < 4) { pf.u[2] = pk2(s[2 * s2 + 1][0], s[2 * s2 + 1][1]); pf.u[3] = pk2(s[2 * s2 + 1][2], s[2 * s2 + 1][3]); } else { pf.u[2] = 0u; pf.u[3] = 0u; }
+#pragma unroll
+            for (int dt = 0; dt < 4; ++dt) {
+                union { bf16x8 v; u32x2 h[2]; } vf;
+                vf.h[0] = *(const u32x2*)(Vt + (16 * dt + fr) * 264 + 16 * T0 + 4 * fq);
+                vf.h[1] = *(const u32x2*)(Vt + (16 * dt + fr) * 264 + 16 * T1 + 4 * fq);
+                o[dt] = __builtin_amdgcn_mfma_f32_16x16x32_bf16(vf.v, pf.v, o[dt], 0, 0, 0);
+            }
+        }
+        const float il = 1.f / l;
+        bf16_t* op = Og + ((size_t)g * M + rowq) * 256 + hg * 64 + 4 * fq;
+#pragma unroll
+        for (int dt = 0; dt < 4; ++dt) { u32x2 wv; wv.x = pk2(o[dt][0] * il, o[dt][1] * il); wv.y = pk2(o[dt][2] * il, o[dt][3] * il); *(u32x2*)(op + 16 * dt) = wv; }
+        if (fq == 0) lse[((size_t)g * M + rowq) * 4 + hg] = mx + __logf(l);
 }
 __device__ __forceinline__ void attn_phase(unsigned char* lds, const bf16_t* Q, const bf16_t* K, const bf16_t* V, bf16_t* Og, float* lse, int G, int bid, const int wv) {
     bf16_t* Ks = (bf16_t*)lds;
@@ -398,82 +476,34 @@
     int tid_ = KTID(wv);
     const int tid = tid_, w = tid >> 6, lane = tid & 63, fr = lane & 15, fq = lane >> 4;
     constexpr int NU = ATT_REP * BATCH * 12 * 64;
-    u32x4 kreg[4], vreg[4];
-#define ATT_LOADKV(uu) do { const AttnUnit n_ = attn_decode((uu) % (BATCH * 12 * 64)); const size_t br_ = (size_t)n_.b * SEQ; \
+    u32x4 kA[4], vA[4], kB[4], vB[4]; bf16x8 qA[2], qB[2];
+#define ATT_LOAD(kr_, vr_, qr_, uu) do { const AttnUnit n_ = attn_decode((uu) % (BATCH * 12 * 64)); const size_t br_ = (size_t)n_.b * SEQ; \
         _Pragma("unroll") for (int c_ = 0; c_ < 4; ++c_) { const int p_ = tid + 512 * c_; \
-            { const int key_ = p_ >> 3, seg_ = p_ & 7, l_ = 128 * (n_.i - 1) + key_; kreg[c_] = (u32x4){0u, 0u, 0u, 0u}; \
-              if (l_ >= 0) kreg[c_] = *(const u32x4*)(K + (br_ + (size_t)l_ * n_.d + n_.r) * AW + n_.h * 64 + seg_ * 8); } \
-            { const int seg_ = p_ >> 8, key_ = p_ & 255, l_ = 128 * (n_.i - 1) + key_; vreg[c_] = (u32x4){0u, 0u, 0u, 0u}; \
-              if (l_ >= 0) vreg[c_] = *(const u32x4*)(V + (br_ + (size_t)l_ * n_.d + n_.r) * AW + n_.h * 64 + seg_ * 8); } } } while (0)
-    if (bid < NU) ATT_LOADKV(bid);
-    for (int u_ = bid; u_ < NU; u_ += G) {
-        const AttnUnit U = attn_decode(u_ % (BATCH * 12 * 64));
-        const int h = U.h, g = U.g, hg = U.hg, d = U.d, r = U.r, i = U.i;
-        const size_t brow = (size_t)U.b * SEQ;
-        __syncthreads();
-#pragma unroll
-        for (int c = 0; c < 4; ++c) {
-            const int p = tid + 512 * c;
-            *(u32x4*)(Ks + (p >> 3) * 72 + (p & 7) * 8) = kreg[c];
-            const u32x4 val = vreg[c];
-            bf16_t* vp = Vt + ((p >> 8) * 8) * 264 + (p & 255);
-            vp[0 * 264] = (bf16_t)(val.x & 0xffffu); vp[1 * 264] = (bf16_t)(val.x >> 16); vp[2 * 264] = (bf16_t)(val.y & 0xffffu); vp[3 * 264] = (bf16_t)(val.y >> 16);
-            vp[4 * 264] = (bf16_t)(val.z & 0xffffu); vp[5 * 264] = (bf16_t)(val.z >> 16); vp[6 * 264] = (bf16_t)(val.w & 0xffffu); vp[7 * 264] = (bf16_t)(val.w >> 16);
-        }
-        const size_t rowq = brow + (size_t)(128 * i + 16 * w + fr) * d + r;
-        bf16x8 qf[2];
-#pragma unroll
-        for (int ks = 0; ks < 2; ++ks) qf[ks] = *(const bf16x8*)(Q + rowq * AW + h * 64 + ks * 32 + fq * 8);
-        if (u_ + G < NU) ATT_LOADKV(u_ + G);
-        __syncthreads();
-        f32x4 s[10];
-#pragma unroll
-        for (int tt = 0; tt < 10; ++tt) {
-            const int T = w + tt, Tc = T < 16 ? T : 15;
-            const bf16x8 k0 = *(const bf16x8*)(Ks + (16 * Tc + fr) * 72 + fq * 8), k1 = *(const bf16x8*)(Ks + (16 * Tc + fr) * 72 + 32 + fq * 8);
-            f32x4 a = (f32x4){0.f, 0.f, 0.f, 0.f};
-            a = __builtin_amdgcn_mfma_f32_16x16x32_bf16(k0, qf[0], a, 0, 0, 0);
-            a = __builtin_amdgcn_mfma_f32_16x16x32_bf16(k1, qf[1], a, 0, 0, 0);
-            s[tt] = a;
-        }
-        const int qi = 16 * w + fr; float mx = -INFINITY;
-#pragma unroll
-        for (int tt = 0; tt < 10; ++tt)
-#pragma unroll
-            for (int e = 0; e < 4; ++e) {
-                const int ki = 16 * (w + tt) + 4 * fq + e;
-                const bool valid = (ki >= qi) && (ki <= qi + 128) && (ki < 256) && (i > 0 || ki >= 128);
-                s[tt][e] = valid ? s[tt][e] : -INFINITY; mx = fmaxf(mx, s[tt][e]);
-            }
-        mx = fmaxf(mx, __shfl_xor(mx, 16)); mx = fmaxf(mx, __shfl_xor(mx, 32));
-        float l = 0.f;
-#pragma unroll
-        for (int tt = 0; tt < 10; ++tt)
-#pragma unroll
-            for (int e = 0; e < 4; ++e) { const float p = __expf(s[tt][e] - mx); s[tt][e] = p; l += p; }
-        l += __shfl_xor(l, 16); l += __shfl_xor(l, 32);
-        f32x4 o[4];
-#pragma unroll
-        for (int dt = 0; dt < 4; ++dt) o[dt] = (f32x4){0.f, 0.f, 0.f, 0.f};
-#pragma unroll
-        for (int s2 = 0; s2 < 5; ++s2) {
-            const int T0 = w + 2 * s2, T1 = T0 + 1, T0c = T0 < 16 ? T0 : 15, T1c = T1 < 16 ? T1 : 15;
-            union { bf16x8 v; unsigned u[4]; } pf;
-            pf.u[0] = pk2(s[2 * s2][0], s[2 * s2][1]); pf.u[1] = pk2(s[2 * s2][2], s[2 * s2][3]);
-            pf.u[2] = pk2(s[2 * s2 + 1][0], s[2 * s2 + 1][1]); pf.u[3] = pk2(s[2 * s2 + 1][2], s[2 * s2 + 1][3]);
-#pragma unroll
-            for (int dt = 0; dt < 4; ++dt) {
-                union { bf16x8 v; u32x2 h[2]; } vf;
-                vf.h[0] = *(const u32x2*)(Vt + (16 * dt + fr) * 264 + 16 * T0c + 4 * fq);
-                vf.h[1] = *(const u32x2*)(Vt + (16 * dt + fr) * 264 + 16 * T1c + 4 * fq);
-                o[dt] = __builtin_amdgcn_mfma_f32_16x16x32_bf16(vf.v, pf.v, o[dt], 0, 0, 0);
-            }
-        }
-        const float il = 1.f / l;
-        bf16_t* op = Og + ((size_t)g * M + rowq) * 256 + hg * 64 + 4 * fq;
-#pragma unroll
-        for (int dt = 0; dt < 4; ++dt) { u32x2 wv; wv.x = pk2(o[dt][0] * il, o[dt][1] * il); wv.y = pk2(o[dt][2] * il, o[dt][3] * il); *(u32x2*)(op + 16 * dt) = wv; }
-        if (fq == 0) lse[((size_t)g * M + rowq) * 4 + hg] = mx + __logf(l);
+            { const int key_ = p_ >> 3, seg_ = p_ & 7, l_ = 128 * (n_.i - 1) + key_; kr_[c_] = (u32x4){0u, 0u, 0u, 0u}; \
+              if (l_ >= 0) kr_[c_] = *(const u32x4*)(K + (br_ + (size_t)l_ * n_.d + n_.r) * AW + n_.h * 64 + seg_ * 8); } \
+            { const int seg_ = p_ >> 8, key_ = p_ & 255, l_ = 128 * (n_.i - 1) + key_; vr_[c_] = (u32x4){0u, 0u, 0u, 0u}; \
+              if (l_ >= 0) vr_[c_] = *(const u32x4*)(V + (br_ + (size_t)l_ * n_.d + n_.r) * AW + n_.h * 64 + seg_ * 8); } } \
+        { const size_t rq_ = br_ + (size_t)(128 * n_.i + 16 * w + fr) * n_.d + n_.r; \
+          _Pragma("unroll") for (int ks_ = 0; ks_ < 2; ++ks_) qr_[ks_] = *(const bf16x8*)(Q + rq_ * AW + n_.h * 64 + ks_ * 32 + fq * 8); } } while (0)
+#define ATT_BODY(kr_, vr_, qr_, ucur, unext) do { \
+        const AttnUnit U = attn_decode((ucur) % (BATCH * 12 * 64)); \
+        const int g = U.g, hg = U.hg, d = U.d, r = U.r, i = U.i; const size_t brow = (size_t)U.b * SEQ; \
+        __syncthreads(); \
+        _Pragma("unroll") for (int c = 0; c < 4; ++c) { const int p = tid + 512 * c; \
+            *(u32x4*)(Ks + (p >> 3) * 72 + (p & 7) * 8) = kr_[c]; \
+            const u32x4 val = vr_[c]; bf16_t* vp = Vt + ((p >> 8) * 8) * 264 + (p & 255); \
+            vp[0 * 264] = (bf16_t)(val.x & 0xffffu); vp[1 * 264] = (bf16_t)(val.x >> 16); vp[2 * 264] = (bf16_t)(val.y & 0xffffu); vp[3 * 264] = (bf16_t)(val.y >> 16); \
+            vp[4 * 264] = (bf16_t)(val.z & 0xffffu); vp[5 * 264] = (bf16_t)(val.z >> 16); vp[6 * 264] = (bf16_t)(val.w & 0xffffu); vp[7 * 264] = (bf16_t)(val.w >> 16); } \
+        const size_t rowq = brow + (size_t)(128 * i + 16 * w + fr) * d + r; \
+        bf16x8 qf[2]; qf[0] = qr_[0]; qf[1] = qr_[1]; \
+        if ((unext) < NU) ATT_LOAD(kr_, vr_, qr_, (unext)); \
+        __syncthreads(); \
+        attn_unit_compute(Ks, Vt, qf, Og, lse, rowq, g, hg, i, w, fr, fq); } while (0)
+    if (bid < NU) ATT_LOAD(kA, vA, qA, bid);
+    if (bid + G < NU) ATT_LOAD(kB, vB, qB, bid + G);
+    for (int u_ = bid; u_ < NU; u_ += 2 * G) {
+        ATT_BODY(kA, vA, qA, u_, u_ + 2 * G);
+        if (u_ + G < NU) ATT_BODY(kB, vB, qB, u_ + G, u_ + 3 * G);
     }
     __syncthreads();
 }
@@ -481,68 +511,106 @@
 template <int CTRL> __device__ __forceinline__ float dpp_f(float x) { return __builtin_bit_cast(float, __builtin_amdgcn_update_dpp(0, __builtin_bit_cast(int, x), CTRL, 0xf, 0xf, true)); }
 __device__ __forceinline__ float row16_sum(float x) { x += dpp_f<0x128>(x); x += dpp_f<0x124>(x); x += dpp_f<0x122>(x); x += dpp_f<0x121>(x); return x; }
 constexpr int TC = 32;
-constexpr int SC_BUF = TC * 5 * 64 * 4;
+constexpr int SC_BUF = TC * 4 * 64 * 4 + 256;
 constexpr int SC_V = TC * 32 * 4;
 typedef float f32x2 __attribute__((ext_vector_type(2)));
-struct ScanOps { f32x4 a0, a1, q0, q1, w0, w1, b0, b1, k0, k1; f32x2 bk; float v; };
-__device__ __forceinline__ void scan_phase(unsigned char* lds, const bf16_t* Rz, const bf16_t* Wm, const bf16_t* Kz, const bf16_t* Vz, const bf16_t* Aa, const float* mu, const float* pkk, const float* pka, const float* prk, float* BCo, bf16_t* Y, int G, int bid, const int wv) {
+struct ScanOps { f32x4 a0, a1, q0, q1, b0, b1, k0, k1; float kr, v; };
+__device__ __forceinline__ void scan_phase(unsigned char* lds, const bf16_t* Rz, const bf16_t* LAp, const bf16_t* Kz, const bf16_t* Vz, const bf16_t* Lwp, const bf16_t* Lap, const float* w0p, const float* a0p, const float* mu, const float* pkk, const float* pka, const float* prk, float* BCo, bf16_t* Y, int G, int bid, const int wv) {
     int tid_ = KTID(wv);
     const int tid = tid_, w = __builtin_amdgcn_readfirstlane(tid >> 6), lane = tid & 63, kq = lane & 15, rw = lane >> 4;
     float* const kb0 = (float*)lds; float* const vb0 = (float*)(lds + 2 * SC_BUF); float* const yb0 = (float*)(lds + 2 * SC_BUF + 2 * SC_V);
     float* const bb0 = (float*)(lds + 2 * SC_BUF + 4 * SC_V);
+    float* const xb0 = (float*)(lds + 2 * SC_BUF + 4 * SC_V + 2 * TC * 8);
 #define KB(bi) (kb0 + (bi) * (SC_BUF / 4))
 #define VB(bi) (vb0 + (bi) * (SC_V / 4))
 #define YB(bi) (yb0 + (bi) * (SC_V / 4))
 #define BB(bi) (bb0 + (bi) * (TC * 2))
+#define XB(bi, m) (xb0 + ((bi) * 2 + (m)) * (TC * 68))
     constexpr int NCH = SEQ / TC;
     for (int u = bid; u < BATCH * 16 * 2; u += G) {
         const int half = u & 1, h = (u >> 1) & 15, b = u >> 5;
         const size_t row0 = (size_t)b * SEQ;
         __syncthreads();
         if (w >= 4) {
+            const int hw = w - 4, fr = lane & 15, fq = lane >> 4;
+            bf16x8 Bw[2], Ba[2];
+#pragma unroll
+            for (int ks = 0; ks < 2; ++ks) { Bw[ks] = *(const bf16x8*)(Lwp + (size_t)(h * 64 + 16 * hw + fr) * 128 + 32 * ks + 8 * fq); Ba[ks] = *(const bf16x8*)(Lap + (size_t)(h * 64 + 16 * hw + fr) * 128 + 32 * ks + 8 * fq); }
+            const float bw0 = w0p[h * 64 + 16 * hw + fr], ba0 = a0p[h * 64 + 16 * hw + fr];
             const int ht = tid - 256, st = ht >> 3, sg = ht & 7;
             const size_t goff = (row0 + st) * D + h * 64 + sg * 8;
-            const int lo = st * 320 + sg * 8;
+            const int lo = st * 256 + sg * 8;
             const bool hv = ht < 128;
             const size_t voff = (row0 + (ht >> 2)) * D + h * 64 + half * 32 + (ht & 3) * 8; const int lov = (ht >> 2) * 32 + (ht & 3) * 8;
             bf16_t* yo = Y + voff;
-            float mur[8], muk[8], muv[8], kkp[8], kap[8], rkp[8];
-#pragma unroll
-            for (int i = 0; i < 8; ++i) { const int cc = h * 64 + sg * 8 + i; mur[i] = mu[cc]; muk[i] = mu[1024 + cc]; kkp[i] = pkk[cc]; kap[i] = pka[cc]; rkp[i] = prk[cc];
-                muv[i] = mu[2048 + h * 64 + half * 32 + (ht & 3) * 8 + i]; }
-            struct HReg { u32x4 rc, rp, kc, kp, om, aa, vc, vp; };
+            const int cc0 = h * 64 + sg * 8, cv0 = 2048 + h * 64 + half * 32 + (ht & 3) * 8;
+            struct HReg { u32x4 rc, rp, kc, kp, vc, vp; };
             HReg P, Q; P.vc = (u32x4){0u, 0u, 0u, 0u}; P.vp = P.vc; Q.vc = P.vc; Q.vp = P.vc;
             const u32x4 z4 = (u32x4){0u, 0u, 0u, 0u};
 #define SC_ISSUE(X, c) do { const size_t o_ = (size_t)(c) * TC * D; const bool first_ = ((c) == 0 && st == 0); \
-                X.rc = *(const u32x4*)(Rz + goff + o_); X.kc = *(const u32x4*)(Kz + goff + o_); X.om = *(const u32x4*)(Wm + goff + o_); X.aa = *(const u32x4*)(Aa + goff + o_); \
+                X.rc = *(const u32x4*)(Rz + goff + o_); X.kc = *(const u32x4*)(Kz + goff + o_); \
                 X.rp = first_ ? z4 : *(const u32x4*)(Rz + goff + o_ - D); X.kp = first_ ? z4 : *(const u32x4*)(Kz + goff + o_ - D); \
                 if (hv) { X.vc = *(const u32x4*)(Vz + voff + o_); X.vp = ((c) == 0 && ht < 4) ? z4 : *(const u32x4*)(Vz + voff + o_ - D); } } while (0)
 #define SC_ST8(dst, f) do { *(f32x4*)(dst) = (f32x4){f[0], f[1], f[2], f[3]}; *(f32x4*)((dst) + 4) = (f32x4){f[4], f[5], f[6], f[7]}; } while (0)
-#define SC_COMMIT(X, bi, c) do { float rc_[8], rp_[8], kc_[8], kp_[8], om_[8], av_[8]; float* kb_ = KB(bi) + lo; \
-                unpack8(X.rc, rc_); unpack8(X.rp, rp_); unpack8(X.kc, kc_); unpack8(X.kp, kp_); unpack8(X.om, om_); unpack8(X.aa, av_); \
-                float kk_[8], ko_[8], bo_[8], wr_[8]; float ss_ = 0.f, bs_ = 0.f, sbr_ = 0.f, skr_ = 0.f; \
+#define SC_COMMIT(X, bi, c) do { float rc_[8], rp_[8], kc_[8], kp_[8], pt_[8], pp_[8], av_[8]; float* kb_ = KB(bi) + lo; \
+                int ci_ = cc0; asm volatile("" : "+v"(ci_));     \
+                float mur[8], muk[8], kkp[8], kap[8], rkp[8]; \
+                { const f32x4 a_ = *(const f32x4*)(mu + ci_), b_ = *(const f32x4*)(mu + ci_ + 4); mur[0] = a_.x; mur[1] = a_.y; mur[2] = a_.z; mur[3] = a_.w; mur[4] = b_.x; mur[5] = b_.y; mur[6] = b_.z; mur[7] = b_.w; } \
+                { const f32x4 a_ = *(const f32x4*)(mu + 1024 + ci_), b_ = *(const f32x4*)(mu + 1024 + ci_ + 4); muk[0] = a_.x; muk[1] = a_.y; muk[2] = a_.z; muk[3] = a_.w; muk[4] = b_.x; muk[5] = b_.y; muk[6] = b_.z; muk[7] = b_.w; } \
+                { const f32x4 a_ = *(const f32x4*)(pkk + ci_), b_ = *(const f32x4*)(pkk + ci_ + 4); kkp[0] = a_.x; kkp[1] = a_.y; kkp[2] = a_.z; kkp[3] = a_.w; kkp[4] = b_.x; kkp[5] = b_.y; kkp[6] = b_.z; kkp[7] = b_.w; } \
+                { const f32x4 a_ = *(const f32x4*)(pka + ci_), b_ = *(const f32x4*)(pka + ci_ + 4); kap[0] = a_.x; kap[1] = a_.y; kap[2] = a_.z; kap[3] = a_.w; kap[4] = b_.x; kap[5] = b_.y; kap[6] = b_.z; kap[7] = b_.w; } \
+                { const f32x4 a_ = *(const f32x4*)(prk + ci_), b_ = *(const f32x4*)(prk + ci_ + 4); rkp[0] = a_.x; rkp[1] = a_.y; rkp[2] = a_.z; rkp[3] = a_.w; rkp[4] = b_.x; rkp[5] = b_.y; rkp[6] = b_.z; rkp[7] = b_.w; } \
+                unpack8(X.rc, rc_); unpack8(X.rp, rp_); unpack8(X.kc, kc_); unpack8(X.kp, kp_); \
+                { const float* x0_ = XB(bi, 0) + st * 68 + sg * 8; const float* x1_ = XB(bi, 1) + st * 68 + sg * 8; const f32x4 p0_ = *(const f32x4*)x0_, p1_ = *(const f32x4*)(x0_ + 4), q0_ = *(const f32x4*)x1_, q1_ = *(const f32x4*)(x1_ + 4); \
+                  pt_[0] = p0_.x; pt_[1] = p0_.y; pt_[2] = p0_.z; pt_[3] = p0_.w; pt_[4] = p1_.x; pt_[5] = p1_.y; pt_[6] = p1_.z; pt_[7] = p1_.w; \
+                  av_[0] = q0_.x; av_[1] = q0_.y; av_[2] = q0_.z; av_[3] = q0_.w; av_[4] = q1_.x; av_[5] = q1_.y; av_[6] = q1_.z; av_[7] = q1_.w; \
+                  if (st > 0) { const f32x4 r0_ = *(const f32x4*)(x0_ - 68), r1_ = *(const f32x4*)(x0_ - 64); pp_[0] = r0_.x; pp_[1] = r0_.y; pp_[2] = r0_.z; pp_[3] = r0_.w; pp_[4] = r1_.x; pp_[5] = r1_.y; pp_[6] = r1_.z; pp_[7] = r1_.w; } \
+                  else { _Pragma("unroll") for (int i_ = 0; i_ < 8; ++i_) pp_[i_] = 1.f; } } \
+                float kk_[8], ko_[8], bo_[8], qq_[8]; float ss_ = 0.f, bs_ = 0.f, sbr_ = 0.f, skr_ = 0.f; \
                 _Pragma("unroll") for (int i_ = 0; i_ < 8; ++i_) { const float r_ = rc_[i_] + (rp_[i_] - rc_[i_]) * mur[i_]; const float kz_ = kc_[i_] + (kp_[i_] - kc_[i_]) * muk[i_]; \
-                    kk_[i_] = kz_ * kkp[i_]; ss_ += kk_[i_] * kk_[i_]; ko_[i_] = kz_ * (1.f + (av_[i_] - 1.f) * kap[i_]); bs_ += r_ * ko_[i_] * rkp[i_]; skr_ += ko_[i_] * r_; \
-                    om_[i_] = 1.f - om_[i_]; wr_[i_] = om_[i_] * r_; rc_[i_] = r_; } \
+                    kk_[i_] = kz_ * kkp[i_]; ss_ += kk_[i_] * kk_[i_]; ko_[i_] = kz_ * (1.f + (av_[i_] - 1.f) * kap[i_]); bs_ += r_ * ko_[i_] * rkp[i_]; skr_ += ko_[i_] * r_; rc_[i_] = r_; } \
                 ss_ += dpp_f<0x141>(ss_); ss_ += dpp_f<0xB1>(ss_); ss_ += dpp_f<0x4E>(ss_); \
                 const float inv_ = __builtin_amdgcn_rsqf(fmaxf(ss_, 1e-24f)); \
-                _Pragma("unroll") for (int i_ = 0; i_ < 8; ++i_) { const float k2_ = kk_[i_] * inv_; bo_[i_] = k2_ * av_[i_]; sbr_ += bo_[i_] * rc_[i_]; kk_[i_] = -k2_; } \
+                _Pragma("unroll") for (int i_ = 0; i_ < 8; ++i_) { const float k2_ = kk_[i_] * inv_; bo_[i_] = k2_ * av_[i_]; sbr_ += bo_[i_] * rc_[i_]; kk_[i_] = -k2_ * pp_[i_]; }     \
                 bs_ += dpp_f<0x141>(bs_); sbr_ += dpp_f<0x141>(sbr_); skr_ += dpp_f<0x141>(skr_); bs_ += dpp_f<0xB1>(bs_); sbr_ += dpp_f<0xB1>(sbr_); skr_ += dpp_f<0xB1>(skr_); \
                 bs_ += dpp_f<0x4E>(bs_); sbr_ += dpp_f<0x4E>(sbr_); skr_ += dpp_f<0x4E>(skr_); \
-                SC_ST8(kb_, kk_); SC_ST8(kb_ + 64, wr_); SC_ST8(kb_ + 128, om_); SC_ST8(kb_ + 192, bo_); SC_ST8(kb_ + 256, ko_); \
-                if (sg == 0) { *(f32x2*)(BB(bi) + st * 2) = (f32x2){sbr_, skr_}; if (half == 0) BCo[(row0 + (size_t)(c) * TC + st) * 16 + h] = bs_; } \
-                if (hv) { float vc_[8], vp_[8]; unpack8(X.vc, vc_); unpack8(X.vp, vp_); _Pragma("unroll") for (int i_ = 0; i_ < 8; ++i_) vc_[i_] += (vp_[i_] - vc_[i_]) * muv[i_]; float* d_ = VB(bi) + lov; SC_ST8(d_, vc_); } } while (0)
+                  \
+                _Pragma("unroll") for (int i_ = 0; i_ < 8; ++i_) { qq_[i_] = pt_[i_] * rc_[i_] + sbr_ * kk_[i_]; const float ip_ = __builtin_amdgcn_rcpf(pt_[i_]); bo_[i_] *= ip_; ko_[i_] *= ip_; } \
+                SC_ST8(kb_, kk_); SC_ST8(kb_ + 64, qq_); SC_ST8(kb_ + 128, bo_); SC_ST8(kb_ + 192, ko_); \
+                if (st == TC - 1) { float* pe_ = KB(bi) + TC * 256 + sg * 8; SC_ST8(pe_, pt_); }     \
+                if (sg == 0) { BB(bi)[st] = skr_; if (half == 0) BCo[(row0 + (size_t)(c) * TC + st) * 16 + h] = bs_; } \
+                if (hv) { float vc_[8], vp_[8], muv[8]; { int cv_ = cv0; asm volatile("" : "+v"(cv_)); const f32x4 a_ = *(const f32x4*)(mu + cv_), b_ = *(const f32x4*)(mu + cv_ + 4); muv[0] = a_.x; muv[1] = a_.y; muv[2] = a_.z; muv[3] = a_.w; muv[4] = b_.x; muv[5] = b_.y; muv[6] = b_.z; muv[7] = b_.w; } unpack8(X.vc, vc_); unpack8(X.vp, vp_); _Pragma("unroll") for (int i_ = 0; i_ < 8; ++i_) vc_[i_] += (vp_[i_] - vc_[i_]) * muv[i_]; float* d_ = VB(bi) + lov; SC_ST8(d_, vc_); } } while (0)
 #define SC_YOUT(c) do { if (hv) { const float* yp_ = YB((c) & 1) + lov; const f32x4 y0_ = *(const f32x4*)yp_, y1_ = *(const f32x4*)(yp_ + 4); \
                 u32x4 o_; o_.x = pk2(y0_.x, y0_.y); o_.y = pk2(y0_.z, y0_.w); o_.z = pk2(y1_.x, y1_.y); o_.w = pk2(y1_.z, y1_.w); *(u32x4*)(yo + (size_t)(c) * TC * D) = o_; } } while (0)
-            SC_ISSUE(P, 0); SC_ISSUE(Q, 1); SC_COMMIT(P, 0, 0);
+#define SC_MM(c) do { const bf16_t* la_ = LAp + (row0 + (size_t)(c) * TC + fr) * LAW + 8 * fq; float* xw_ = XB((c) & 1, 0) + (4 * fq) * 68 + 16 * hw + fr; float* xa_ = XB((c) & 1, 1) + (4 * fq) * 68 + 16 * hw + fr; \
+                float run_ = 1.f;     \
+                _Pragma("unroll") for (int mt_ = 0; mt_ < 2; ++mt_) { \
+                    const bf16x8 aw0_ = *(const bf16x8*)(la_ + (size_t)(16 * mt_) * LAW), aw1_ = *(const bf16x8*)(la_ + (size_t)(16 * mt_) * LAW + 32), \
+                                 aa0_ = *(const bf16x8*)(la_ + (size_t)(16 * mt_) * LAW + 64), aa1_ = *(const bf16x8*)(la_ + (size_t)(16 * mt_) * LAW + 96); \
+                    f32x4 dw_ = (f32x4){0.f, 0.f, 0.f, 0.f}, da_ = dw_; \
+                    dw_ = __builtin_amdgcn_mfma_f32_16x16x32_bf16(aw0_, Bw[0], dw_, 0, 0, 0); dw_ = __builtin_amdgcn_mfma_f32_16x16x32_bf16(aw1_, Bw[1], dw_, 0, 0, 0); \
+                    da_ = __builtin_amdgcn_mfma_f32_16x16x32_bf16(aa0_, Ba[0], da_, 0, 0, 0); da_ = __builtin_amdgcn_mfma_f32_16x16x32_bf16(aa1_, Ba[1], da_, 0, 0, 0); \
+                      \
+                    float p_[4]; \
+                    _Pragma("unroll") for (int i_ = 0; i_ < 4; ++i_) { const float w_ = __expf(-0.60653065971f * sigm(dw_[i_] + bw0)); p_[i_] = i_ ? p_[i_ - 1] * w_ : w_; } \
+                      \
+                    float x_ = p_[3]; { const float y_ = __shfl_up(x_, 16); if (fq >= 1) x_ *= y_; } { const float y_ = __shfl_up(x_, 32); if (fq >= 2) x_ *= y_; } \
+                    float ex_ = __shfl_up(x_, 16); if (fq == 0) ex_ = 1.f; ex_ *= run_; \
+                    _Pragma("unroll") for (int i_ = 0; i_ < 4; ++i_) { xw_[(16 * mt_ + i_) * 68] = p_[i_] * ex_; xa_[(16 * mt_ + i_) * 68] = sigm(da_[i_] + ba0); } \
+                    run_ *= __shfl(x_, 48 + fr);     } } while (0)
+            SC_ISSUE(P, 0); SC_ISSUE(Q, 1); SC_MM(0); SC_MM(1);
+            __syncthreads();
+            SC_COMMIT(P, 0, 0);
             __syncthreads();
             for (int c = 0; c < NCH; c += 2) {
                 if (c + 2 < NCH) SC_ISSUE(P, c + 2);
                 if (c > 0) SC_YOUT(c - 1);
+                if (c + 2 < NCH) SC_MM(c + 2);
                 SC_COMMIT(Q, 1, c + 1);
                 __syncthreads();
                 if (c + 3 < NCH) SC_ISSUE(Q, c + 3);
                 SC_YOUT(c);
+                if (c + 3 < NCH) SC_MM(c + 3);
                 if (c + 2 < NCH) SC_COMMIT(P, 0, c + 2);
                 __syncthreads();
             }
@@ -550,13 +618,14 @@
         } else {
             const int kq8 = lane & 7, rowA = w * 8 + (lane >> 3);
             __syncthreads();
+            __syncthreads();
             f32x2 S0 = (f32x2){0.f, 0.f}, S1 = S0, S2 = S0, S3 = S0;
             for (int c = 0; c < NCH; ++c) {
                 const int bi = c & 1;
                 const float* kbp = KB(bi) + kq8 * 8; const float* vbp = VB(bi) + rowA; const float* bbp = BB(bi); float* ybp = YB(bi) + rowA;
-#define SC_LOAD(dst, t) do { const float* q_ = kbp + (t) * 320; dst.a0 = *(const f32x4*)q_; dst.a1 = *(const f32x4*)(q_ + 4); dst.q0 = *(const f32x4*)(q_ + 64); dst.q1 = *(const f32x4*)(q_ + 68); \
-                dst.w0 = *(const f32x4*)(q_ + 128); dst.w1 = *(const f32x4*)(q_ + 132); dst.b0 = *(const f32x4*)(q_ + 192); dst.b1 = *(const f32x4*)(q_ + 196); dst.k0 = *(const f32x4*)(q_ + 256); dst.k1 = *(const f32x4*)(q_ + 260); \
-                dst.v = vbp[(t) * 32]; dst.bk = *(const f32x2*)(bbp + (t) * 2); } while (0)
+#define SC_LOAD(dst, t) do { const float* q_ = kbp + (t) * 256; dst.a0 = *(const f32x4*)q_; dst.a1 = *(const f32x4*)(q_ + 4); dst.q0 = *(const f32x4*)(q_ + 64); dst.q1 = *(const f32x4*)(q_ + 68); \
+                dst.b0 = *(const f32x4*)(q_ + 128); dst.b1 = *(const f32x4*)(q_ + 132); dst.k0 = *(const f32x4*)(q_ + 192); dst.k1 = *(const f32x4*)(q_ + 196); \
+                dst.v = vbp[(t) * 32]; dst.kr = bbp[(t)]; } while (0)
 #define LO2(V_) ((f32x2){(V_).x, (V_).y})
 #define HI2(V_) ((f32x2){(V_).z, (V_).w})
                 ScanOps o0, o1, o2; SC_LOAD(o0, 0); SC_LOAD(o1, 1);
@@ -573,16 +642,17 @@
                     sa += dpp_f<0xB1>(sa); ys += dpp_f<0xB1>(ys);
                     sa += dpp_f<0x4E>(sa); ys += dpp_f<0x4E>(ys);
                     const f32x2 sa2 = (f32x2){sa, sa}, v2 = (f32x2){o0.v, o0.v};
-                    f32x2 t0 = LO2(o0.k0) * v2, t1 = HI2(o0.k0) * v2, t2 = LO2(o0.k1) * v2, t3 = HI2(o0.k1) * v2;
-                    t0 = __builtin_elementwise_fma(LO2(o0.b0), sa2, t0); t1 = __builtin_elementwise_fma(HI2(o0.b0), sa2, t1);
-                    t2 = __builtin_elementwise_fma(LO2(o0.b1), sa2, t2); t3 = __builtin_elementwise_fma(HI2(o0.b1), sa2, t3);
-                    S0 = __builtin_elementwise_fma(S0, LO2(o0.w0), t0); S1 = __builtin_elementwise_fma(S1, HI2(o0.w0), t1);
-                    S2 = __builtin_elementwise_fma(S2, LO2(o0.w1), t2); S3 = __builtin_elementwise_fma(S3, HI2(o0.w1), t3);
-                    const float y = ys + sa * o0.bk.x + o0.v * o0.bk.y;
+                    S0 = __builtin_elementwise_fma(LO2(o0.k0), v2, S0); S1 = __builtin_elementwise_fma(HI2(o0.k0), v2, S1);
+                    S2 = __builtin_elementwise_fma(LO2(o0.k1), v2, S2); S3 = __builtin_elementwise_fma(HI2(o0.k1), v2, S3);
+                    S0 = __builtin_elementwise_fma(LO2(o0.b0), sa2, S0); S1 = __builtin_elementwise_fma(HI2(o0.b0), sa2, S1);
+                    S2 = __builtin_elementwise_fma(LO2(o0.b1), sa2, S2); S3 = __builtin_elementwise_fma(HI2(o0.b1), sa2, S3);
+                    const float y = ys + o0.v * o0.kr;
                     yr = (kq8 == (t & 7)) ? y : yr;
                     if ((t & 7) == 7) ybp[(t - 7 + kq8) * 32] = yr;
                     o0 = o1; o1 = o2;
                 }
+                { const float* pe = KB(bi) + TC * 256 + kq8 * 8; const f32x4 e0 = *(const f32x4*)pe, e1 = *(const f32x4*)(pe + 4);
+                  S0 *= LO2(e0); S1 *= HI2(e0); S2 *= LO2(e1); S3 *= HI2(e1); }
                 __syncthreads();
             }
         }
@@ -673,7 +743,7 @@
 #define CB(i) ((bf16_t*)(ws + WS_C(i)))
 #define D1P ((bf16_t*)ap->out)
 #define YSP ((bf16_t*)((unsigned char*)ap->out + CH))
-#define X2P ((float*)(ws + WS_C(2)))
+#define X2P ((float*)(ws + WS_C(1)))
 #define ATTOP CB(2)
 #define OGP YSP
 #if MK_MULTI
@@ -700,10 +770,10 @@
         float* scr = (float*)(lds + wave * 16896);
         tr_job(INP(I_F1G), INP(I_F1U), FF, D, WB(WS_WGU1), D, 2 * FF, 1, 0, 0, scr, gw, NGW, lane);
         tr_job(INP(I_F1D), nullptr, D, FF, WB(WS_WD1), FF, D, 0, 0, D, scr, gw, NGW, lane);
-        tr_job(INP(I_F2G), INP(I_F2U), FF, D, WB(WS_WGU2), D, 2 * FF, 1, 0, 0, scr, gw, NGW, lane);
+        tr_job(INP(I_F2G), INP(I_F2U), FF, D, WB(WS_WGU2), D, 2 * FF, 1, 0, 0, scr, gw, NGW, lane, INP(I_F2N));
         tr_job(INP(I_F2D), nullptr, D, FF, WB(WS_WD2), FF, D, 0, 0, D, scr, gw, NGW, lane);
-        tr_job(INP(I_WIN), nullptr, INC, D, WB(WS_WIN), D, 5888, 0, 0, 5664, scr, gw, NGW, lane);
-        tr_job(INP(I_WIN), nullptr, INC, D, WB(WS_WIN) + (size_t)5888 * D, D, 2048, 0, 5664, INC, scr, gw, NGW, lane);
+        tr_job(INP(I_WIN), nullptr, INC, D, WB(WS_WIN), D, 5888, 0, 0, 5664, scr, gw, NGW, lane, INP(I_MN));
+        tr_job(INP(I_WIN), nullptr, INC, D, WB(WS_WIN) + (size_t)5888 * D, D, 2048, 0, 5664, INC, scr, gw, NGW, lane, INP(I_MN));
         tr_job(INP(I_AUP), nullptr, D, 256, WB(WS_WUP), 256, D, 0, 0, D, scr, gw, NGW, lane);
         tr_job(INP(I_WOUT), nullptr, D, D, WB(WS_WOUT), D, D, 0, 0, D, scr, gw, NGW, lane);
         tr_job(INP(I_WO), nullptr, D, D, WB(WS_WO), D, D, 0, 0, D, scr, gw, NGW, lane);
@@ -718,7 +788,7 @@
             const float rf = (float)rev;
             ((float*)(ws + WS_ROPE))[pos * 16 + j] = __builtin_amdgcn_cosf(rf); ((float*)(ws + WS_ROPE))[pos * 16 + 8 + j] = __builtin_amdgcn_sinf(rf);
         }
-        for (int m = gw; m < M; m += NGW) norm_row(INP(I_X) + (size_t)m * D, nullptr, INP(I_F1N), CB(0) + (size_t)m * D, nullptr, lane);
+        for (int m = gw; m < M; m += 2 * NGW) norm_row2(INP(I_X), INP(I_F1N), CB(0), nullptr, m, m + NGW, lane);
         for (int i = bid * NT + tid; i < M; i += G * NT) { ((float*)(ws + WS_SS1))[i] = 0.f; ((float*)(ws + WS_SS2))[i] = 0.f; }
     }
     SEAM0();
@@ -732,7 +802,7 @@
     PHASE(2) {
         PH_ARGS();
         pg8::Gemm g{CB(1), WB(WS_WD1), M, D, FF, FF, FF}; pg8::StaticOrder S; S.init(M, D, G, bid);
-        pg8::EpiOp<OpRes> E{{INP(I_X), nullptr, nullptr, 0.5f, D1P, CB(0), INP(I_MN), ((float*)(ws + WS_SS1))}};
+        pg8::EpiOp<OpRes> E{{INP(I_X), nullptr, nullptr, 0.5f, nullptr, CB(0), nullptr, ((float*)(ws + WS_SS1))}};
         pg8::gemm_phase(glds, g, S, E, wv);
     }
     SEAM();
@@ -780,7 +850,8 @@
         }
     }
     SEAM();
-    PHASE(7) {
+    PHASE(9) { PH_ARGS(); scan_phase(lds, CB(4), WB(WS_LA), CB(5), CB(6), WB(WS_LW), WB(WS_LA2), INP(I_W0), INP(I_A0), INP(I_MU), INP(I_KK), INP(I_KA), INP(I_RK), (float*)(ws + WS_BC), CB(1), G, bid, wv); }
+    PHASE(10) {
         PH_ARGS();
         for (int it = gw; it < M / 2; it += NGW) {
             const int row = it * 2 + (lane >> 5), pc = lane & 31, hg = pc >> 3;
@@ -794,20 +865,8 @@
             for (int i = 0; i < 8; ++i) o[i] = w0 * a[i] + w1 * bb[i] + w2 * c[i];
             *(u32x4*)(ATTOP + (size_t)row * 256 + pc * 8) = pack8(o);
         }
-        { pg8::Gemm g{WB(WS_LA), WB(WS_LW), M, D, 128, LAW, 128}; pg8::StaticOrder S; S.init(M, D, G, bid);
-          pg8::EpiOp<OpLora<0>> E{{CB(1), INP(I_W0)}};
-          pg8::gemm_phase(glds, g, S, E, wv); }
-        { pg8::Gemm g{WB(WS_LA) + 64, WB(WS_LA2), M, D, 128, LAW, 128}; pg8::StaticOrder S; S.init(M, D, G, bid);
-          pg8::EpiOp<OpLora<1>> E{{CB(3), INP(I_A0)}};
-          pg8::gemm_phase(glds, g, S, E, wv); }
-    }
-    SEAM();
-    PHASE(9) { PH_ARGS(); scan_phase(lds, CB(4), CB(1), CB(5), CB(6), CB(3), INP(I_MU), INP(I_KK), INP(I_KA), INP(I_RK), (float*)(ws + WS_BC), YSP, G, bid, wv); }
-    SEAM();
-    PHASE(10) {
-        PH_ARGS();
         { pg8::Gemm g{WB(WS_LA) + 128, WB(WS_LG), M, D, 256, LAW, 256}; pg8::StaticOrder S; S.init(M, D, G, bid);
-          pg8::EpiOp<OpStoreBf16> E{{CB(1), D, 1.0f}};
+          pg8::EpiOp<OpStoreBf16> E{{CB(3), D, 1.0f}};
           pg8::gemm_phase(glds, g, S, E, wv); }
     }
     SEAM();
@@ -817,7 +876,7 @@
         for (int it = gw; it < (M / 8) * 16; it += NGW) {
             const int h = it & 15; const size_t row = (size_t)(it >> 4) * 8 + r8; const int c0 = h * 64 + seg * 8; const size_t off = row * D + c0;
             float yv[8], vv[8], gv[8], o[8];
-            unpack8(*(const u32x4*)(YSP + off), yv); unpack8(*(const u32x4*)(CB(6) + off), vv); unpack8(*(const u32x4*)(CB(1) + off), gv);
+            unpack8(*(const u32x4*)(CB(1) + off), yv); unpack8(*(const u32x4*)(CB(6) + off), vv); unpack8(*(const u32x4*)(CB(3) + off), gv);
             { float vp[8]; const u32x4 z4 = (u32x4){0u, 0u, 0u, 0u}; unpack8((row & (SEQ - 1)) == 0 ? z4 : *(const u32x4*)(CB(6) + off - D), vp);
 #pragma unroll
               for (int i = 0; i < 8; ++i) vv[i] += (vp[i] - vv[i]) * INP(I_MU)[2048 + c0 + i]; }
@@ -833,31 +892,30 @@
             const float rstd = rsqrtf(q * (1.f / 64.f) + GN_EPS);
 #pragma unroll
             for (int i = 0; i < 8; ++i) o[i] = (yv[i] * rstd * INP(I_LNW)[c0 + i] + INP(I_LNB)[c0 + i] + bc * vv[i]) * gv[i];
-            *(u32x4*)(CB(3) + off) = pack8(o);
-        }
-    }
-    SEAM();
+            *(u32x4*)(CB(4) + off) = pack8(o);
+        }
+    }
     PHASE(12) {
         PH_ARGS();
         { pg8::Gemm g{CB(0), WB(WS_WIN) + (size_t)5888 * D, M, 2048, D, D, D}; pg8::StaticOrder S; S.init(M, 2048, G, bid);
-          pg8::EpiOp<OpGates> E{{CB(4), CB(5), INP(I_GB), ((float*)(ws + WS_SS1))}};
+          pg8::EpiOp<OpGates> E{{(unsigned char*)CB(5), INP(I_GB), ((float*)(ws + WS_SS1))}};
           pg8::gemm_phase(glds, g, S, E, wv); }
         { pg8::Gemm g{ATTOP, WB(WS_WUP), M, D, 256, 256, 256}; pg8::StaticOrder S; S.init(M, D, G, bid);
-          pg8::EpiOp<OpStoreBf16> E{{CB(6), D, 1.0f}};
+          pg8::EpiOp<OpStoreBf16> E{{YSP, D, 1.0f}};
           pg8::gemm_phase(glds, g, S, E, wv); }
     }
     SEAM();
     PHASE(13) {
         PH_ARGS();
-        pg8::Gemm g{CB(3), WB(WS_WOUT), M, D, D, D, D}; pg8::StaticOrder S; S.init(M, D, G, bid);
-        pg8::EpiOp<OpMerge> E{{CB(4), CB(6), CB(5), CB(1)}};
+        pg8::Gemm g{CB(4), WB(WS_WOUT), M, D, D, D, D}; pg8::StaticOrder S; S.init(M, D, G, bid);
+        pg8::EpiOp<OpMerge> E{{(const unsigned char*)CB(5), YSP, CB(3)}};
         pg8::gemm_phase(glds, g, S, E, wv);
     }
     SEAM();
     PHASE(14) {
         PH_ARGS();
-        pg8::Gemm g{CB(1), WB(WS_WO), M, D, D, D, D}; pg8::StaticOrder S; S.init(M, D, G, bid);
-        pg8::EpiOp<OpRes> E{{INP(I_X), D1P, X2P, 1.0f, nullptr, CB(0), INP(I_F2N), ((float*)(ws + WS_SS2))}};
+        pg8::Gemm g{CB(3), WB(WS_WO), M, D, D, D, D}; pg8::StaticOrder S; S.init(M, D, G, bid);
+        pg8::EpiOp<OpRes> E{{nullptr, CB(0), nullptr, 1.0f, nullptr, CB(0), nullptr, ((float*)(ws + WS_SS2))}};
         pg8::gemm_phase(glds, g, S, E, wv);
     }
     SEAM();
@@ -871,13 +929,13 @@
     PHASE(17) {
         PH_ARGS();
         pg8::Gemm g{CB(4), WB(WS_WD2), M, D, FF, FF, FF}; pg8::StaticOrder S; S.init(M, D, G, bid);
-        pg8::EpiOp<OpRes> E{{X2P, nullptr, ap->out, 0.5f, nullptr, nullptr, nullptr, nullptr}};
+        pg8::EpiOp<OpRes> E{{nullptr, CB(0), ap->out, 0.5f, nullptr, nullptr, nullptr, nullptr}};
         pg8::gemm_phase(glds, g, S, E, wv);
     }
     SEAM();
     PHASE(18) {
         PH_ARGS();
-        for (int m = gw; m < M; m += NGW) norm_row(ap->out + (size_t)m * D, nullptr, INP(I_FN), nullptr, ap->out + (size_t)m * D, lane);
+        for (int m = gw; m < M; m += 2 * NGW) norm_row2(ap->out, INP(I_FN), nullptr, ap->out, m, m + NGW, lane);
     }
 }
 constexpr int N_PHASES = 19;
```

After: 5.389 ms. 1.08x faster.
